# Kernel optimization log

Measured on AMD Instinct MI355X. Metric: run time of the kernel, lower is better.

Reference implementation:

```python
"""Hybrid parallel-head-group backbone block for a latent diffusion / flow-matching generator.

Each of the DEPTH layers runs two adaLN-modulated pre-RMSNorm sub-layers:
  1) ONE combined input projection whose columns are split among four head groups that all read
     the same normalised input, in parallel:
       A: windowed GQA (|t-s| <= 128) with a learned per-head sink logit, banded 128-query blocks
       B: dense bidirectional GQA with RMS-normalised q/k and 2-D axial rotary, 128-query blocks
       C: bidirectional mLSTM (exp input gate, sigmoid forget gate, running-max stabiliser), chunkwise
       D: bidirectional Mamba-2 SSD (grouped B/C, centred depthwise conv on x/B/C, SiLU gate), chunked
     their outputs are concatenated over head groups into ONE output projection;
  2) a dense squared-ReLU MLP.
Context tokens form an un-noised prefix through the same weights, modulated by c_ctx; they only read
context, latent tokens read context + latent (one softmax, or scans started from the context state).

Inputs:  x (BATCH, SEQ, D_MODEL), c (BATCH, D_MODEL), ctx (BATCH, CTX_LEN, D_MODEL), c_ctx (D_MODEL,),
         per-layer weights stacked on a leading DEPTH axis.
Output:  (BATCH, SEQ, D_MODEL) latent stream after the final RMSNorm.
"""
import math
import jax, jax.numpy as jnp
from jax import lax
import numpy as np

D_MODEL = 1024
BATCH = 8
SEQ = 4096
DEPTH = 2

GRID_W = 64
CTX_LEN = 256
HEAD_DIM = 64
GROUP_WIDTH = D_MODEL // 4
D_MIX = 4 * GROUP_WIDTH
BLOCK = 128
WINDOW = 128
A_HEADS = GROUP_WIDTH // HEAD_DIM
A_KV = A_HEADS // 2
B_HEADS = GROUP_WIDTH // HEAD_DIM
B_KV = B_HEADS // 2
C_HEADS = GROUP_WIDTH // HEAD_DIM
C_DK = HEAD_DIM
C_DV = HEAD_DIM
C_CHUNK = 128
M_HEADS = GROUP_WIDTH // HEAD_DIM
M_HEADDIM = HEAD_DIM
M_GROUPS = 2
M_DSTATE = 128
M_CONV = 3
M_CHUNK = 128
M_WIDTH = M_HEADS * M_HEADDIM
CONV_CH = M_WIDTH + 2 * M_GROUPS * M_DSTATE
D_FF = 4 * D_MODEL
ROPE_BASE = 10000.0
EPS = 1e-6
SPLIT_SIZES = (
    A_HEADS * HEAD_DIM, A_KV * HEAD_DIM, A_KV * HEAD_DIM,
    B_HEADS * HEAD_DIM, B_KV * HEAD_DIM, B_KV * HEAD_DIM,
    C_HEADS * C_DK, C_HEADS * C_DK, C_HEADS * C_DV, C_HEADS * C_DV,
    4 * C_HEADS,
    M_WIDTH, M_WIDTH, M_GROUPS * M_DSTATE, M_GROUPS * M_DSTATE,
    2 * M_HEADS,
)
SPLIT_POINTS = tuple(int(s) for s in np.cumsum(SPLIT_SIZES)[:-1])
N_IN = int(sum(SPLIT_SIZES))


def rmsnorm(x, g):
    xf = x.astype(jnp.float32)
    y = xf * lax.rsqrt(jnp.mean(xf * xf, axis=-1, keepdims=True) + EPS)
    return (y * g.astype(jnp.float32)).astype(x.dtype)


def axial_rope_tables(rows, dtype):
    row = jnp.repeat(jnp.arange(rows, dtype=jnp.float32), GRID_W)
    col = jnp.tile(jnp.arange(GRID_W, dtype=jnp.float32), rows)
    half = HEAD_DIM // 2
    inv_freq = ROPE_BASE ** (-jnp.arange(0, half, 2, dtype=jnp.float32) / half)
    ang = jnp.concatenate([row[:, None] * inv_freq, col[:, None] * inv_freq], axis=-1)
    return jnp.cos(ang).astype(dtype), jnp.sin(ang).astype(dtype)


def apply_axial_rope(x, cos, sin):
    half = HEAD_DIM // 2
    quarter = half // 2
    parts = []
    for axis in range(2):
        xa = x[..., axis * half:(axis + 1) * half]
        ca = cos[:, None, axis * quarter:(axis + 1) * quarter]
        sa = sin[:, None, axis * quarter:(axis + 1) * quarter]
        x1, x2 = xa[..., :quarter], xa[..., quarter:]
        parts += [x1 * ca - x2 * sa, x2 * ca + x1 * sa]
    return jnp.concatenate(parts, axis=-1)


def attend(qblk, keys, vals, mask=None, sink=None):
    s = jnp.einsum('bqgrd,bkgd->bgrqk', qblk, keys).astype(jnp.float32)
    if mask is not None:
        s = jnp.where(mask, s, -jnp.inf)
    if sink is not None:
        s_sink = jnp.broadcast_to(sink.astype(jnp.float32)[None, :, :, None, None], s.shape[:-1] + (1,))
        p = jax.nn.softmax(jnp.concatenate([s, s_sink], axis=-1), axis=-1)[..., :-1]
    else:
        p = jax.nn.softmax(s, axis=-1)
    return jnp.einsum('bgrqk,bkgd->bqgrd', p.astype(vals.dtype), vals)


def window_attention(lat, ctxp, sink, cos, sin, need_ctx):
    q, k, v = lat
    qc, kc, vc = ctxp
    bsz, n_tok = q.shape[:2]
    n_ctx = qc.shape[1]
    nb = n_tok // BLOCK
    rep = A_HEADS // A_KV
    scale = HEAD_DIM ** -0.5
    q = apply_axial_rope(q.reshape(bsz, n_tok, A_HEADS, HEAD_DIM), cos, sin) * scale
    k = apply_axial_rope(k.reshape(bsz, n_tok, A_KV, HEAD_DIM), cos, sin)
    v = v.reshape(bsz, n_tok, A_KV, HEAD_DIM)
    kc = kc.reshape(bsz, n_ctx, A_KV, HEAD_DIM)
    vc = vc.reshape(bsz, n_ctx, A_KV, HEAD_DIM)
    sink = sink.reshape(A_KV, rep)

    def band(t):
        tb = t.reshape(bsz, nb, BLOCK, A_KV, HEAD_DIM)
        pad = jnp.zeros_like(tb[:, :1])
        prev = jnp.concatenate([pad, tb[:, :-1]], axis=1)
        nxt = jnp.concatenate([tb[:, 1:], pad], axis=1)
        return jnp.moveaxis(jnp.concatenate([prev, tb, nxt], axis=2), 1, 0)

    qb = jnp.moveaxis(q.reshape(bsz, nb, BLOCK, A_KV, rep, HEAD_DIM), 1, 0)
    blk = jnp.arange(nb)[:, None, None]
    q_pos = blk * BLOCK + jnp.arange(BLOCK)[None, :, None]
    k_pos = (blk - 1) * BLOCK + jnp.arange(3 * BLOCK)[None, None, :]
    band_mask = (jnp.abs(q_pos - k_pos) <= WINDOW) & (k_pos >= 0) & (k_pos < n_tok)
    ctx_mask = jnp.ones((BLOCK, n_ctx), dtype=bool)

    def latent_block(args):
        qblk, kb, vb, m = args
        return attend(qblk, jnp.concatenate([kb, kc], axis=1), jnp.concatenate([vb, vc], axis=1),
                      jnp.concatenate([m, ctx_mask], axis=-1), sink)

    y = lax.map(latent_block, (qb, band(k), band(v), band_mask))
    y = jnp.moveaxis(y, 0, 1).reshape(bsz, n_tok, A_HEADS * HEAD_DIM)
    y_ctx = None
    if need_ctx:
        qch = qc.reshape(bsz, n_ctx, A_KV, rep, HEAD_DIM) * scale
        y_ctx = attend(qch, kc, vc, sink=sink).reshape(bsz, n_ctx, A_HEADS * HEAD_DIM)
    return y, y_ctx


def dense_attention(lat, ctxp, g_q, g_k, cos, sin, need_ctx):
    q, k, v = lat
    qc, kc, vc = ctxp
    bsz, n_tok = q.shape[:2]
    n_ctx = qc.shape[1]
    nb = n_tok // BLOCK
    rep = B_HEADS // B_KV
    scale = HEAD_DIM ** -0.5
    q = apply_axial_rope(rmsnorm(q.reshape(bsz, n_tok, B_HEADS, HEAD_DIM), g_q), cos, sin) * scale
    k = apply_axial_rope(rmsnorm(k.reshape(bsz, n_tok, B_KV, HEAD_DIM), g_k), cos, sin)
    v = v.reshape(bsz, n_tok, B_KV, HEAD_DIM)
    kc = rmsnorm(kc.reshape(bsz, n_ctx, B_KV, HEAD_DIM), g_k)
    vc = vc.reshape(bsz, n_ctx, B_KV, HEAD_DIM)
    keys = jnp.concatenate([kc, k], axis=1)
    vals = jnp.concatenate([vc, v], axis=1)
    qb = jnp.moveaxis(q.reshape(bsz, nb, BLOCK, B_KV, rep, HEAD_DIM), 1, 0)
    y = lax.map(lambda qblk: attend(qblk, keys, vals), qb)
    y = jnp.moveaxis(y, 0, 1).reshape(bsz, n_tok, B_HEADS * HEAD_DIM)
    y_ctx = None
    if need_ctx:
        qch = rmsnorm(qc.reshape(bsz, n_ctx, B_KV, rep, HEAD_DIM), g_q) * scale
        y_ctx = attend(qch, kc, vc).reshape(bsz, n_ctx, B_HEADS * HEAD_DIM)
    return y, y_ctx


def flip_time(t, direction):
    return t[:, ::-1] if direction == 1 else t


def mlstm_chunk_scan(q, k, v, ig, fg, state):
    bsz, n_tok, nh, _ = q.shape
    nc = n_tok // C_CHUNK

    def chunks(t):
        return jnp.moveaxis(t.reshape(bsz, nc, C_CHUNK, *t.shape[2:]), 1, 0)

    logf = jax.nn.log_sigmoid(fg)
    tril = jnp.tril(jnp.ones((C_CHUNK, C_CHUNK), dtype=bool))[None, :, :, None]

    def body(carry, inp):
        c_mat, n_vec, m_prev = carry
        qc, kc, vc, ic, lfc = inp
        b = jnp.cumsum(lfc, axis=1)
        dmat = jnp.where(tril, b[:, :, None, :] - b[:, None, :, :] + ic[:, None, :, :], -jnp.inf)
        m_prior = b + m_prev[:, None, :]
        m_t = jnp.maximum(m_prior, dmat.max(axis=2))
        w = jnp.exp(dmat - m_t[:, :, None, :])
        s = jnp.einsum('bthd,bshd->btsh', qc, kc) * w
        decay_prior = jnp.exp(m_prior - m_t)
        num = jnp.einsum('btsh,bshv->bthv', s, vc) + decay_prior[..., None] * jnp.einsum('bthd,bhvd->bthv', qc, c_mat)
        den = s.sum(axis=2) + decay_prior * jnp.einsum('bthd,bhd->bth', qc, n_vec)
        h = num / jnp.maximum(jnp.abs(den), jnp.exp(-m_t))[..., None]
        b_end = b[:, -1]
        g = b_end[:, None, :] - b + ic
        m_new = jnp.maximum(b_end + m_prev, g.max(axis=1))
        wk = jnp.exp(g - m_new[:, None, :])
        carry_decay = jnp.exp(b_end + m_prev - m_new)
        c_new = carry_decay[..., None, None] * c_mat + jnp.einsum('bsh,bshv,bshd->bhvd', wk, vc, kc)
        n_new = carry_decay[..., None] * n_vec + jnp.einsum('bsh,bshd->bhd', wk, kc)
        return (c_new, n_new, m_new), h

    state, hs = lax.scan(body, state, (chunks(q), chunks(k), chunks(v), chunks(ig), chunks(logf)))
    return jnp.moveaxis(hs, 0, 1).reshape(bsz, n_tok, nh, v.shape[-1]), state


def mlstm_mixer(lat, ctxp, b_i, b_f, g_head, need_ctx):
    f32 = jnp.float32

    def heads(q, k, v, gates):
        bsz, n = q.shape[:2]
        qh = q.reshape(bsz, n, C_HEADS, C_DK).astype(f32) * C_DK ** -0.5
        kh = k.reshape(bsz, n, C_HEADS, C_DK).astype(f32)
        vh = v.reshape(bsz, n, C_HEADS, C_DV).astype(f32)
        g = gates.reshape(bsz, n, 4, C_HEADS).astype(f32)
        ig = g[:, :, 0::2] + b_i.astype(f32)
        fg = g[:, :, 1::2] + b_f.astype(f32)
        return qh, kh, vh, ig, fg

    q, k, v, o, gates = lat
    qc, kc, vc, oc, gatesc = ctxp
    lat_h = heads(q, k, v, gates)
    ctx_h = heads(qc, kc, vc, gatesc)
    bsz = q.shape[0]
    outs_lat, outs_ctx = [], []
    for d in range(2):
        state0 = (jnp.zeros((bsz, C_HEADS, C_DV, C_DK), f32), jnp.zeros((bsz, C_HEADS, C_DK), f32),
                  jnp.zeros((bsz, C_HEADS), f32))
        cq, ck, cv, ci, cf = ctx_h
        hc, st = mlstm_chunk_scan(flip_time(cq, d), flip_time(ck, d), flip_time(cv, d),
                                  flip_time(ci[:, :, d], d), flip_time(cf[:, :, d], d), state0)
        lq, lk, lv, li, lf = lat_h
        hl, _ = mlstm_chunk_scan(flip_time(lq, d), flip_time(lk, d), flip_time(lv, d),
                                 flip_time(li[:, :, d], d), flip_time(lf[:, :, d], d), st)
        outs_lat.append(flip_time(hl, d))
        outs_ctx.append(flip_time(hc, d))

    def finish(h, og):
        b, n = h.shape[:2]
        hn = rmsnorm(h, g_head.reshape(C_HEADS, C_DV)).reshape(b, n, C_HEADS * C_DV)
        return (hn * jax.nn.sigmoid(og.astype(f32))).astype(og.dtype)

    y = finish(outs_lat[0] + outs_lat[1], o)
    y_ctx = finish(outs_ctx[0] + outs_ctx[1], oc) if need_ctx else None
    return y, y_ctx


def depthwise_conv(u, w, b):
    ch = u.shape[-1]
    y = lax.conv_general_dilated(u, w[:, None, :].astype(u.dtype), window_strides=(1,),
                                 padding=[(M_CONV // 2, M_CONV // 2)],
                                 dimension_numbers=('NWC', 'WIO', 'NWC'), feature_group_count=ch)
    return y + b.astype(u.dtype)


def ssd_chunk_scan(x, dt, a, bmat, cmat, h0):
    bsz, n_tok, nh, hp = x.shape
    nc = n_tok // M_CHUNK

    def chunks(t):
        return jnp.moveaxis(t.reshape(bsz, nc, M_CHUNK, *t.shape[2:]), 1, 0)

    tril = jnp.tril(jnp.ones((M_CHUNK, M_CHUNK), dtype=bool))[None, :, :, None]

    def body(h, inp):
        xc, dtc, bc, cc = inp
        cum = jnp.cumsum(dtc * a, axis=1)
        decay = jnp.exp(jnp.where(tril, cum[:, :, None, :] - cum[:, None, :, :], -jnp.inf))
        s = jnp.einsum('bthn,bshn->btsh', cc, bc) * decay * dtc[:, None, :, :]
        y = jnp.einsum('btsh,bshp->bthp', s, xc) + jnp.exp(cum)[..., None] * jnp.einsum('bthn,bhpn->bthp', cc, h)
        w_end = jnp.exp(cum[:, -1:, :] - cum) * dtc
        h_new = jnp.exp(cum[:, -1, :])[:, :, None, None] * h + jnp.einsum('bsh,bshp,bshn->bhpn', w_end, xc, bc)
        return h_new, y

    h_fin, ys = lax.scan(body, h0, (chunks(x), chunks(dt), chunks(bmat), chunks(cmat)))
    return jnp.moveaxis(ys, 0, 1).reshape(bsz, n_tok, nh, hp), h_fin


def mamba_mixer(lat, ctxp, conv_w, conv_b, a_log, dt_bias, d_skip, g_ssm, need_ctx):
    f32 = jnp.float32

    def prep(xm, bm, cm, dt):
        bsz, n = xm.shape[:2]
        u = jax.nn.silu(depthwise_conv(jnp.concatenate([xm, bm, cm], axis=-1), conv_w, conv_b)).astype(f32)
        xs, bs, cs = jnp.split(u, [M_WIDTH, M_WIDTH + M_GROUPS * M_DSTATE], axis=-1)
        rep = M_HEADS // M_GROUPS
        xs = xs.reshape(bsz, n, M_HEADS, M_HEADDIM)
        bs = jnp.repeat(bs.reshape(bsz, n, M_GROUPS, M_DSTATE), rep, axis=2)
        cs = jnp.repeat(cs.reshape(bsz, n, M_GROUPS, M_DSTATE), rep, axis=2)
        dts = jax.nn.softplus(dt.reshape(bsz, n, 2, M_HEADS).astype(f32) + dt_bias.astype(f32))
        return xs, bs, cs, dts

    xm, z, bm, cm, dt = lat
    xmc, zc, bmc, cmc, dtc = ctxp
    lat_p = prep(xm, bm, cm, dt)
    ctx_p = prep(xmc, bmc, cmc, dtc)
    a = -jnp.exp(a_log.astype(f32))
    bsz = xm.shape[0]
    outs_lat, outs_ctx = [], []
    for d in range(2):
        h0 = jnp.zeros((bsz, M_HEADS, M_HEADDIM, M_DSTATE), f32)
        cx, cb, cc, cdt = ctx_p
        yc, st = ssd_chunk_scan(flip_time(cx, d), flip_time(cdt[:, :, d], d), a[d],
                                flip_time(cb, d), flip_time(cc, d), h0)
        lx, lb, lc, ldt = lat_p
        yl, _ = ssd_chunk_scan(flip_time(lx, d), flip_time(ldt[:, :, d], d), a[d],
                               flip_time(lb, d), flip_time(lc, d), st)
        outs_lat.append(flip_time(yl, d))
        outs_ctx.append(flip_time(yc, d))

    def finish(y, xs, zz):
        b, n = zz.shape[:2]
        y = (y + d_skip.astype(f32)[:, None] * xs).reshape(b, n, M_WIDTH)
        return rmsnorm(y * jax.nn.silu(zz.astype(f32)), g_ssm).astype(zz.dtype)

    y = finish(outs_lat[0] + outs_lat[1], lat_p[0], z)
    y_ctx = finish(outs_ctx[0] + outs_ctx[1], ctx_p[0], zc) if need_ctx else None
    return y, y_ctx


def sq_relu_ffn(h, w1, w2):
    return jnp.square(jax.nn.relu(h @ w1)) @ w2


def setup_inputs(seed: int = 0) -> dict:
    key = jax.random.key(seed)
    ks = jax.random.split(key, 26)
    f32 = jnp.float32

    def nrm(k, shape, s):
        return jax.random.normal(k, shape, f32) * s

    dt0 = jnp.exp(jax.random.uniform(ks[18], (DEPTH, 2, M_HEADS), f32, math.log(1e-3), math.log(1e-1)))
    return {
        'x': nrm(ks[0], (BATCH, SEQ, D_MODEL), 1.0),
        'c': nrm(ks[1], (BATCH, D_MODEL), 1.0),
        'ctx': nrm(ks[2], (BATCH, CTX_LEN, D_MODEL), 1.0),
        'c_ctx': nrm(ks[3], (D_MODEL,), 1.0),
        'w_ada': nrm(ks[4], (DEPTH, D_MODEL, 6 * D_MODEL), 0.5 * D_MODEL ** -0.5),
        'b_ada': nrm(ks[5], (DEPTH, 6 * D_MODEL), 0.02),
        'g_norm1': 1.0 + nrm(ks[6], (DEPTH, D_MODEL), 0.02),
        'g_norm2': 1.0 + nrm(ks[7], (DEPTH, D_MODEL), 0.02),
        'w_in': nrm(ks[8], (DEPTH, D_MODEL, N_IN), D_MODEL ** -0.5),
        'sink_a': nrm(ks[9], (DEPTH, A_HEADS), 1.0),
        'g_q_b': 1.0 + nrm(ks[10], (DEPTH, HEAD_DIM), 0.02),
        'g_k_b': 1.0 + nrm(ks[11], (DEPTH, HEAD_DIM), 0.02),
        'b_igate': nrm(ks[12], (DEPTH, 2, C_HEADS), 0.1),
        'b_fgate': jnp.linspace(3.0, 6.0, C_HEADS, dtype=f32)[None, None, :] + nrm(ks[13], (DEPTH, 2, C_HEADS), 0.1),
        'g_mlstm': 1.0 + nrm(ks[14], (DEPTH, C_HEADS * C_DV), 0.02),
        'conv_w': nrm(ks[15], (DEPTH, M_CONV, CONV_CH), M_CONV ** -0.5),
        'conv_b': nrm(ks[16], (DEPTH, CONV_CH), 0.02),
        'a_log': jnp.log(jax.random.uniform(ks[17], (DEPTH, 2, M_HEADS), f32, 1.0, 16.0)),
        'dt_bias': dt0 + jnp.log(-jnp.expm1(-dt0)),
        'd_skip': 1.0 + nrm(ks[19], (DEPTH, M_HEADS), 0.1),
        'g_ssm': 1.0 + nrm(ks[20], (DEPTH, M_WIDTH), 0.02),
        'w_out': nrm(ks[21], (DEPTH, D_MIX, D_MODEL), D_MIX ** -0.5),
        'w_ff1': nrm(ks[22], (DEPTH, D_MODEL, D_FF), D_MODEL ** -0.5),
        'w_ff2': nrm(ks[23], (DEPTH, D_FF, D_MODEL), D_FF ** -0.5),
        'g_final': 1.0 + nrm(ks[24], (D_MODEL,), 0.02),
    }


def reference(x, c, ctx, c_ctx, w_ada, b_ada, g_norm1, g_norm2, w_in, sink_a, g_q_b, g_k_b,
              b_igate, b_fgate, g_mlstm, conv_w, conv_b, a_log, dt_bias, d_skip, g_ssm,
              w_out, w_ff1, w_ff2, g_final):
    n_tok = x.shape[1]
    rows = n_tok // GRID_W
    cos, sin = axial_rope_tables(rows, x.dtype)
    xc = ctx
    for layer in range(DEPTH):
        need_ctx = layer < DEPTH - 1
        mod = jax.nn.silu(c) @ w_ada[layer] + b_ada[layer]
        mod_c = jax.nn.silu(c_ctx) @ w_ada[layer] + b_ada[layer]
        sh1, sc1, gt1, sh2, sc2, gt2 = jnp.split(mod[:, None, :], 6, axis=-1)
        sh1c, sc1c, gt1c, sh2c, sc2c, gt2c = jnp.split(mod_c[None, None, :], 6, axis=-1)

        h = rmsnorm(x, g_norm1[layer]) * (1 + sc1) + sh1
        hc = rmsnorm(xc, g_norm1[layer]) * (1 + sc1c) + sh1c
        p = jnp.split(h @ w_in[layer], SPLIT_POINTS, axis=-1)
        pc = jnp.split(hc @ w_in[layer], SPLIT_POINTS, axis=-1)
        ya, ya_c = window_attention(p[0:3], pc[0:3], sink_a[layer], cos, sin, need_ctx)
        yb, yb_c = dense_attention(p[3:6], pc[3:6], g_q_b[layer], g_k_b[layer], cos, sin, need_ctx)
        ym, ym_c = mlstm_mixer(p[6:11], pc[6:11], b_igate[layer], b_fgate[layer], g_mlstm[layer], need_ctx)
        yd, yd_c = mamba_mixer(p[11:16], pc[11:16], conv_w[layer], conv_b[layer], a_log[layer],
                               dt_bias[layer], d_skip[layer], g_ssm[layer], need_ctx)
        x = x + gt1 * (jnp.concatenate([ya, yb, ym, yd], axis=-1) @ w_out[layer])
        h2 = rmsnorm(x, g_norm2[layer]) * (1 + sc2) + sh2
        x = x + gt2 * sq_relu_ffn(h2, w_ff1[layer], w_ff2[layer])

        if need_ctx:
            xc = xc + gt1c * (jnp.concatenate([ya_c, yb_c, ym_c, yd_c], axis=-1) @ w_out[layer])
            h2c = rmsnorm(xc, g_norm2[layer]) * (1 + sc2c) + sh2c
            xc = xc + gt2c * sq_relu_ffn(h2c, w_ff1[layer], w_ff2[layer])
    return rmsnorm(x, g_final)
```

## Files before the change

### kernel.hip

```cpp
#define MK_LAUNCH_MODE 0
#include <hip/hip_runtime.h>
#include <hip/hip_bf16.h>
#include <hip/hip_cooperative_groups.h>
#include <cstdint>
#include <cstdio>
#include <cmath>
#define GAS __attribute__((address_space(1)))
#define LAS __attribute__((address_space(3)))
namespace mk {
constexpr int NB = 8, T = 4096, NC = 256, RB = T + NC, M = NB * RB, DM = 1024, NP = 3328, DFF = 4096, TPB = RB / 256, NINO = 3096;
constexpr float EPS = 1e-6f, L2E = 1.4426950408889634f;
constexpr float QC2 = 0.125f * 1.4426950408889634f;
typedef unsigned short bf16;
typedef unsigned u32x4 __attribute__((ext_vector_type(4)));
typedef unsigned u32x2 __attribute__((ext_vector_type(2)));
typedef float f32x4 __attribute__((ext_vector_type(4)));
typedef float f32x16 __attribute__((ext_vector_type(16)));
typedef short bf16x8 __attribute__((ext_vector_type(8)));
typedef short s16x4 __attribute__((ext_vector_type(4)));
typedef float f32x2v __attribute__((ext_vector_type(2)));
typedef __bf16 bf16x2v __attribute__((ext_vector_type(2)));

constexpr size_t MiB = 1u << 20;
constexpr size_t WS_CTL = 0, CTL_ZERO_BYTES = 1 * MiB;
constexpr size_t WS_MOD = 1 * MiB;
constexpr size_t WS_CS = 2 * MiB;
constexpr size_t WS_G = 4 * MiB;
constexpr size_t WS_XC = 9 * MiB;
constexpr size_t WS_W = 17 * MiB;
constexpr size_t W_LAYER = (size_t)(NP + DM + DFF + DFF) * 1024 * 2;
constexpr size_t WO_IN = 0, WO_OUT = (size_t)NP * DM * 2, WO_1 = WO_OUT + (size_t)DM * DM * 2, WO_2 = WO_1 + (size_t)DFF * DM * 2;
constexpr size_t WS_H = 66 * MiB;
constexpr size_t WS_P = 134 * MiB;
constexpr size_t WS_Y = 355 * MiB;
constexpr size_t WS_U = WS_P;
constexpr size_t WS_UC = 423 * MiB;
constexpr size_t WS_END = 474 * MiB;
static_assert(WS_W + 2 * W_LAYER <= WS_H && WS_H + (size_t)M * DM * 2 <= WS_P && WS_P + (size_t)M * NP * 2 <= WS_Y && WS_U + (size_t)M * DFF * 2 <= WS_UC && WS_UC + (size_t)M * 768 * 2 <= WS_END, "ws map");
constexpr size_t WS_HC = WS_H, WS_YD = WS_H + (size_t)2 * M * 256 * 2;
constexpr int CW_BAR = 4096;
constexpr int CW_QUEUE = 16384;

__device__ __forceinline__ unsigned cvtpk(float lo, float hi) { f32x2v v = {lo, hi}; bf16x2v b = __builtin_convertvector(v, bf16x2v); return __builtin_bit_cast(unsigned, b); }
__device__ __forceinline__ float bf_lo(unsigned w) { return __uint_as_float(w << 16); }
__device__ __forceinline__ float bf_hi(unsigned w) { return __uint_as_float(w & 0xffff0000u); }
__device__ __forceinline__ float bf2f(bf16 v) { return __uint_as_float(((unsigned)v) << 16); }
__device__ __forceinline__ bf16 f2bf(float f) { return (bf16)(cvtpk(f, 0.f) & 0xffffu); }
__device__ __forceinline__ float wave_sum(float v) {
#pragma unroll
  for (int o = 1; o < 64; o <<= 1) v += __shfl_xor(v, o);
  return v;
}
__device__ __forceinline__ int crow(int r, int hi) { return (r & 3) + 8 * (r >> 2) + 4 * hi; }
__device__ __forceinline__ size_t lat_off(int b, int t) { return ((size_t)b * T + t) * DM; }
__device__ __forceinline__ size_t ctx_off(int b, int j) { return ((size_t)b * NC + j) * DM; }
}
typedef GAS unsigned gu32;
typedef GAS unsigned long long gu64;

#define XB_TMO      128
#define XB_XCNT(j)  (256  + 64 * (j))
#define XB_XSUB(j)  (1280 + 64 * (j))
#define XB_XGEN(j)  (2304 + 64 * (j))
#define XB_TOP      3328
#define XB_TOPGEN   3392
#define XCD_BAR_WORDS 3456
#define XB_SPIN_CAP (1u << 18)

__device__ __forceinline__ unsigned xb_ld(unsigned* p)              { return __hip_atomic_load(p, __ATOMIC_RELAXED, __HIP_MEMORY_SCOPE_AGENT); }
__device__ __forceinline__ unsigned xb_add(unsigned* p, unsigned v) { return __hip_atomic_fetch_add(p, v, __ATOMIC_RELAXED, __HIP_MEMORY_SCOPE_AGENT); }
__device__ __forceinline__ unsigned xb_xcc_id() { return (unsigned)__builtin_amdgcn_s_getreg((3 << 11) | 20) & 0xFu; }
#define XB_SPIN(cond, bar) do { unsigned _sp = 0; while (cond) { __builtin_amdgcn_s_sleep(1); \
    if ((++_sp & 255u) == 0u) { if (xb_ld(&(bar)[XB_TMO])) break; if (_sp > XB_SPIN_CAP) { atomicAdd(&(bar)[XB_TMO], 1u); break; } } } } while (0)

struct XcdBarrier {
    unsigned* bar; unsigned x;
    volatile LAS unsigned* st;
};

__device__ __forceinline__ XcdBarrier xcd_barrier_post(unsigned* bar, volatile LAS unsigned* st) {
    XcdBarrier b; b.bar = bar; b.x = xb_xcc_id(); b.st = st;
    if (threadIdx.x == 0) (void)xb_add(&bar[XB_XCNT(b.x)], 1u);
    return b;
}
__device__ __forceinline__ void xcd_barrier_complete(unsigned* bar, unsigned x, unsigned& nloc, unsigned& nx) {
    const unsigned G = gridDim.x * gridDim.y * gridDim.z;
    unsigned sum, cnt, mine, sp = 0u;
    for (;;) {
        sum = 0u; cnt = 0u; mine = 0u;
#pragma unroll 1
        for (unsigned j = 0; j < 16; ++j) { const unsigned c = xb_ld(&bar[XB_XCNT(j)]); sum += c; cnt += (c > 0u) ? 1u : 0u; mine = (j == x) ? c : mine; }
        if (sum == G) break;
        __builtin_amdgcn_s_sleep(1);
        if ((++sp & 255u) == 0u) { if (xb_ld(&bar[XB_TMO])) break; if (sp > XB_SPIN_CAP) { atomicAdd(&bar[XB_TMO], 1u); break; } }
    }
    nloc = mine > 0u ? mine : 1u; nx = cnt > 0u ? cnt : 1u;
}

__device__ __forceinline__ void xcd_barrier(const XcdBarrier& b) {
    asm volatile("s_waitcnt vmcnt(0)" ::: "memory");
    __syncthreads();
    if (threadIdx.x == 0) {
        unsigned* bar = b.bar;
        __builtin_amdgcn_s_waitcnt(0);
        unsigned nloc = b.st[0], nx = b.st[1];
        if (nloc == 0u) { xcd_barrier_complete(bar, b.x, nloc, nx); b.st[0] = nloc; b.st[1] = nx; }
        const unsigned old = xb_add(&bar[XB_XSUB(b.x)], 1u);
        const unsigned gen = old / nloc;
        if (old + 1u == (gen + 1u) * nloc) {
            __builtin_amdgcn_fence(__ATOMIC_RELEASE, "agent");
            asm volatile("s_waitcnt vmcnt(0)" ::: "memory");
            const unsigned og = xb_add(&bar[XB_TOP], 1u);
            const unsigned tg = og / nx;
            if (og + 1u == (tg + 1u) * nx) xb_add(&bar[XB_TOPGEN], 1u);
            else XB_SPIN(xb_ld(&bar[XB_TOPGEN]) == tg, bar);
            __builtin_amdgcn_fence(__ATOMIC_ACQUIRE, "agent");
            xb_add(&bar[XB_XGEN(b.x)], 1u);
            asm volatile("s_waitcnt vmcnt(0)" ::: "memory");
        } else {
            XB_SPIN(xb_ld(&bar[XB_XGEN(b.x)]) == gen, bar);
            __builtin_amdgcn_fence(__ATOMIC_ACQUIRE, "agent");
            asm volatile("s_waitcnt vmcnt(0)" ::: "memory");
        }
    }
    __syncthreads();
}
namespace pg8 {
#define PG8_LAS __attribute__((address_space(3)))
typedef unsigned short bf16_t;
typedef short bf16x8 __attribute__((ext_vector_type(8)));
typedef float f32x4 __attribute__((ext_vector_type(4)));
typedef unsigned u32x4 __attribute__((ext_vector_type(4)));
constexpr int BM = 256, BK = 64, HALF = 128, HTB = HALF * BK * 2  , STAGE_BYTES = 8 * HTB, NXCD = 8, WGM = 8;

__host__ __device__ __forceinline__ int lds_byte(int r, int c) { const int st = (r >> 4) * 2 + (c >> 5), rr = r & 15, cc = c & 31, ob = rr * 64 + cc * 2; return st * 1024 + (ob ^ (((ob >> 9) & 1) << 5)); }
__host__ __device__ __forceinline__ void stage_rc(int b, int& R, int& C) { const int st = b / 1024, sb = b % 1024, swz = sb ^ (((sb >> 9) & 1) << 5); R = (st >> 1) * 16 + swz / 64; C = (st & 1) * 32 + (swz % 64) / 2; }
__host__ __device__ __forceinline__ int perm32(int rho) { const int n = rho >> 4, i = rho & 15; return 8 * (i >> 2) + 4 * n + (i & 3); }

struct Unit { int pm, pn; };
struct Gemm { const bf16_t* A; const bf16_t* Bt; int M, N, K; };

struct StaticOrder {
    int nM, nN, nwg, G, c;
    __host__ __device__ void init(int M, int N, int G_, int c_) { nM = M / BM; nN = N / BM; nwg = nM * nN; G = G_; c = c_; }
    __host__ __device__ bool next(int i, Unit& u) const {
        const long L = (long)i * G + c; if (L >= nwg) return false;
        int wgid = (int)L; { const int q = nwg / NXCD, r = nwg % NXCD, xcd = wgid % NXCD, off = wgid / NXCD; wgid = (xcd < r ? xcd * (q + 1) : r * (q + 1) + (xcd - r) * q) + off; }
        const int nig = WGM * nN, gid = wgid / nig, fm = gid * WGM, gsz = (nM - fm) < WGM ? (nM - fm) : WGM;
        u.pm = fm + ((wgid % nig) % gsz); u.pn = (wgid % nig) / gsz; return true;
    }
    __device__ __forceinline__ void a_ready(const Unit&) const {}
    __device__ __forceinline__ void done(const Unit&) const {}
};

__device__ __forceinline__ unsigned cvt_pk_bf16(float lo, float hi) { unsigned r; asm volatile("v_cvt_pk_bf16_f32 %0, %1, %2" : "=v"(r) : "v"(lo), "v"(hi)); return r; }
typedef float f32x2 __attribute__((ext_vector_type(2)));
__device__ __forceinline__ f32x2 gelu_pk(f32x2 v) {
    const f32x2 av = __builtin_elementwise_abs(v), d = av * 0.2316418882f + 1.0f;
    f32x2 t; t.x = __builtin_amdgcn_rcpf(d.x); t.y = __builtin_amdgcn_rcpf(d.y);
    f32x2 q = t * 0.5307027145f + (-0.7265760135f); q = q * t + 0.7107068705f; q = q * t + (-0.142248368f); q = q * t + 0.127414796f; q = q * t;
    const f32x2 s = (v * v) * (-0.72134752044f);
    f32x2 e; e.x = __builtin_amdgcn_exp2f(s.x); e.y = __builtin_amdgcn_exp2f(s.y);
    const f32x2 m = v * (q * e), r = v - m;
    f32x2 o; o.x = v.x < 0.f ? m.x : r.x; o.y = v.y < 0.f ? m.y : r.y; return o;
}

template <int ACT  > struct EpiBf16 {
    static constexpr bool PERM = true, AFTER_DRAIN = false; static_assert(ACT == 0 || ACT == 1, "EpiBf16: ACT is 0 (none) or 1 (gelu_pk)");
    bf16_t* O; int ldc; const float* bias; int split_cols; size_t split_stride; float scale0;
    __device__ __forceinline__ void operator()(const f32x4 (&acc)[2][2][4][2], const Unit& u, int wr, int wc, int fr, int fq) const {
        const int row0 = u.pm * BM + wr * 64 + fr; int colt = u.pn * BM; bf16_t* base = O;
        float sc = 1.f; if (split_cols) { const int t = colt / split_cols; base += (size_t)t * split_stride; colt -= t * split_cols; if (t == 0) sc = scale0; }
        const int col0 = colt + wc * 32 + 8 * fq, bcol0 = u.pn * BM + wc * 32 + 8 * fq;
        f32x4 bv[2][2];
#pragma unroll
        for (int bj = 0; bj < 2; ++bj)
#pragma unroll
            for (int n = 0; n < 2; ++n) bv[bj][n] = bias ? *(const f32x4*)(bias + bcol0 + bj * HALF + 4 * n) : (f32x4){0.f, 0.f, 0.f, 0.f};
#pragma unroll
        for (int ai = 0; ai < 2; ++ai)
#pragma unroll
            for (int m = 0; m < 4; ++m) { bf16_t* rowp = base + (size_t)(row0 + ai * HALF + m * 16) * ldc + col0;
#pragma unroll
                for (int bj = 0; bj < 2; ++bj) { f32x4 v0 = acc[ai][bj][m][0] + bv[bj][0], v1 = acc[ai][bj][m][1] + bv[bj][1];
                    if (ACT == 1) { f32x2 a = gelu_pk((f32x2){v0[0], v0[1]}), b = gelu_pk((f32x2){v0[2], v0[3]}), c = gelu_pk((f32x2){v1[0], v1[1]}), d = gelu_pk((f32x2){v1[2], v1[3]});
                        v0 = (f32x4){a.x, a.y, b.x, b.y}; v1 = (f32x4){c.x, c.y, d.x, d.y}; }
                    v0 = v0 * sc; v1 = v1 * sc; u32x4 w; w.x = cvt_pk_bf16(v0[0], v0[1]); w.y = cvt_pk_bf16(v0[2], v0[3]); w.z = cvt_pk_bf16(v1[0], v1[1]); w.w = cvt_pk_bf16(v1[2], v1[3]);
                    *(u32x4*)(rowp + bj * HALF) = w; } }
    }
};
template <class Epi, class Sched, bool ALIGN_EPI = false, bool SP2 = false>
__device__ __forceinline__ void gemm_phase(PG8_LAS unsigned char* lds, const Gemm g, const Sched& S, const Epi& E) {
    int tid_ = threadIdx.x; asm volatile("" : "+v"(tid_));
    const int tid = tid_, wid = __builtin_amdgcn_readfirstlane(tid >> 6), lane = tid & 63, wr = wid >> 2, wc = wid & 3, fr = lane & 15, fq = lane >> 4;
    const int K = g.K, nt = K / BK;
    unsigned voffA[2], voffB[2];
#pragma unroll
    for (int i = 0; i < 2; ++i) { int R, C; stage_rc(tid * 16 + i * 8192, R, C); const int Rb = Epi::PERM ? ((R & ~31) + perm32(R & 31)) : R;
        voffA[i] = (unsigned)(R * K + C) * 2u; voffB[i] = (unsigned)(Rb * K + C) * 2u; }
    const size_t kstep = (size_t)(BK * 2);
    const size_t hstep = (size_t)HALF * K * 2;
    const size_t tstep = 2 * hstep;
    const unsigned ldsw = (unsigned)wid * 1024u;
    const int aoff = lds_byte(wr * 64 + fr, fq * 8), boff = lds_byte(wc * 32 + fr, fq * 8);
#define PG8_SA(b, h) (((b) * 2 + (h)) * HTB)
#define PG8_SB(b, h) ((4 + (b) * 2 + (h)) * HTB)
#define PG8_STAGE(bufoff, gbase, voff) do { _Pragma("unroll") for (int _i = 0; _i < 2; ++_i) \
        __builtin_amdgcn_global_load_lds((const unsigned*)((const char*)(gbase) + (voff)[_i]), (PG8_LAS unsigned*)(lds + (bufoff) + ldsw + _i * 8192), 16, 0, 0); } while (0)
#define PG8_LDA(dst, b, h) do { _Pragma("unroll") for (int m = 0; m < 4; ++m) _Pragma("unroll") for (int k = 0; k < 2; ++k) dst[m][k] = *(const PG8_LAS bf16x8*)(lds + PG8_SA(b, h) + aoff + m * 2048 + k * 1024); } while (0)
#define PG8_LDB(dst, b, h) do { _Pragma("unroll") for (int n = 0; n < 2; ++n) _Pragma("unroll") for (int k = 0; k < 2; ++k) dst[n][k] = *(const PG8_LAS bf16x8*)(lds + PG8_SB(b, h) + boff + n * 2048 + k * 1024); } while (0)
#define PG8_MMA(ai, bj, At, Bt) do { __builtin_amdgcn_s_setprio(1); _Pragma("unroll") for (int m = 0; m < 4; ++m) _Pragma("unroll") for (int n = 0; n < 2; ++n) _Pragma("unroll") for (int k = 0; k < 2; ++k) \
        acc[ai][bj][m][n] = __builtin_amdgcn_mfma_f32_16x16x32_bf16(Bt[n][k], At[m][k], acc[ai][bj][m][n], 0, 0, 0); __builtin_amdgcn_s_setprio(0); } while (0)
#define PG8_WAIT_V(n) asm volatile("s_waitcnt vmcnt(" #n ")" ::: "memory")
#define PG8_WAIT_L(n) asm volatile("s_waitcnt lgkmcnt(" #n ")" ::: "memory")
#define PG8_BAR __builtin_amdgcn_s_barrier()
#define PG8_SCHED __builtin_amdgcn_sched_barrier(0)
    Unit cur, nxt; int ui = 0;
    if (!S.next(0, cur)) return;
    f32x4 acc[2][2][4][2];
#pragma unroll
    for (int a = 0; a < 2; ++a)
#pragma unroll
        for (int b = 0; b < 2; ++b)
#pragma unroll
            for (int m = 0; m < 4; ++m)
#pragma unroll
                for (int n = 0; n < 2; ++n) acc[a][b][m][n] = (f32x4){0.f, 0.f, 0.f, 0.f};
    bf16x8 At[4][2], B0[2][2], B1[2][2];
    const char* cA = (const char*)g.A + (size_t)cur.pm * tstep; const char* cB = (const char*)g.Bt + (size_t)cur.pn * tstep;
    S.a_ready(cur);
    if constexpr (SP2) {
        PG8_STAGE(PG8_SB(0, 0), cB, voffB); PG8_STAGE(PG8_SB(0, 1), cB + hstep, voffB); PG8_STAGE(PG8_SA(0, 0), cA, voffA); PG8_STAGE(PG8_SA(0, 1), cA + hstep, voffA);
        if (wr == 1) PG8_BAR;
        PG8_WAIT_V(2); PG8_BAR;
        PG8_STAGE(PG8_SB(1, 0), cB + kstep, voffB); PG8_STAGE(PG8_SA(1, 0), cA + kstep, voffA); PG8_STAGE(PG8_SB(1, 1), cB + hstep + kstep, voffB);
        PG8_WAIT_V(6); PG8_BAR;
    } else {
        PG8_STAGE(PG8_SB(0, 0), cB, voffB); PG8_STAGE(PG8_SA(0, 0), cA, voffA); PG8_STAGE(PG8_SB(0, 1), cB + hstep, voffB); PG8_STAGE(PG8_SA(0, 1), cA + hstep, voffA);
        if (wr == 1) PG8_BAR;
        PG8_WAIT_V(4); PG8_BAR;
        PG8_STAGE(PG8_SB(1, 0), cB + kstep, voffB); PG8_STAGE(PG8_SA(1, 0), cA + kstep, voffA); PG8_STAGE(PG8_SB(1, 1), cB + hstep + kstep, voffB);
        PG8_WAIT_V(6); PG8_BAR;
    }
    for (;;) {
        const bool has_next = S.next(ui + 1, nxt);
        const char* nA = has_next ? (const char*)g.A + (size_t)nxt.pm * tstep : cA; const char* nB = has_next ? (const char*)g.Bt + (size_t)nxt.pn * tstep : cB;
        for (int t = 0; t < nt; t += 2) {
            const bool last = (t == nt - 2);
            const char* a1 = cA + (size_t)(t + 1) * kstep;
            const char* a2 = last ? nA : cA + (size_t)(t + 2) * kstep; const char* b2 = last ? nB : cB + (size_t)(t + 2) * kstep;
            const char* a3 = a2 + kstep; const char* b3 = b2 + kstep;
            if (last && has_next) S.a_ready(nxt);
            if constexpr (SP2) {
            PG8_LDB(B0, 0, 0); PG8_LDB(B1, 0, 1); PG8_SCHED; PG8_LDA(At, 0, 0); PG8_STAGE(PG8_SA(1, 1), a1 + hstep, voffA);
            PG8_WAIT_V(8); PG8_WAIT_L(0); PG8_BAR; PG8_MMA(0, 0, At, B0); PG8_MMA(0, 1, At, B1); PG8_BAR; PG8_SCHED;
            PG8_LDA(At, 0, 1); PG8_STAGE(PG8_SB(0, 0), b2, voffB); PG8_STAGE(PG8_SB(0, 1), b2 + hstep, voffB); PG8_STAGE(PG8_SA(0, 0), a2, voffA);
            PG8_WAIT_V(8); PG8_WAIT_L(0); PG8_BAR; PG8_MMA(1, 0, At, B0); PG8_MMA(1, 1, At, B1); PG8_BAR; PG8_SCHED;
            PG8_LDB(B0, 1, 0); PG8_LDB(B1, 1, 1); PG8_SCHED; PG8_LDA(At, 1, 0); PG8_STAGE(PG8_SA(0, 1), a2 + hstep, voffA);
            PG8_WAIT_V(8); PG8_WAIT_L(0); PG8_BAR; PG8_MMA(0, 0, At, B0); PG8_MMA(0, 1, At, B1); PG8_BAR; PG8_SCHED;
            PG8_LDA(At, 1, 1); PG8_STAGE(PG8_SB(1, 0), b3, voffB); PG8_STAGE(PG8_SB(1, 1), b3 + hstep, voffB); PG8_STAGE(PG8_SA(1, 0), a3, voffA);
            PG8_WAIT_V(8); PG8_WAIT_L(0); PG8_BAR; PG8_MMA(1, 0, At, B0); PG8_MMA(1, 1, At, B1); PG8_BAR; PG8_SCHED;
            } else {
            PG8_LDB(B0, 0, 0); PG8_SCHED; PG8_LDA(At, 0, 0); PG8_STAGE(PG8_SA(1, 1), a1 + hstep, voffA);
            PG8_WAIT_L(8); PG8_BAR; PG8_WAIT_L(0); PG8_MMA(0, 0, At, B0); PG8_BAR; PG8_SCHED;
            PG8_LDB(B1, 0, 1); PG8_STAGE(PG8_SB(0, 0), b2, voffB);
            PG8_BAR; PG8_WAIT_L(0); PG8_MMA(0, 1, At, B1); PG8_BAR;
            PG8_LDA(At, 0, 1); PG8_STAGE(PG8_SA(0, 0), a2, voffA);
            PG8_BAR; PG8_WAIT_L(0); PG8_MMA(1, 0, At, B0); PG8_BAR; PG8_SCHED;
            PG8_STAGE(PG8_SB(0, 1), b2 + hstep, voffB);
            PG8_WAIT_V(6); PG8_BAR; PG8_MMA(1, 1, At, B1); PG8_BAR;
            PG8_LDB(B0, 1, 0); PG8_SCHED; PG8_LDA(At, 1, 0); PG8_STAGE(PG8_SA(0, 1), a2 + hstep, voffA);
            PG8_WAIT_L(8); PG8_BAR; PG8_WAIT_L(0); PG8_MMA(0, 0, At, B0); PG8_BAR; PG8_SCHED;
            PG8_LDB(B1, 1, 1); PG8_STAGE(PG8_SB(1, 0), b3, voffB);
            PG8_BAR; PG8_WAIT_L(0); PG8_MMA(0, 1, At, B1); PG8_BAR;
            PG8_LDA(At, 1, 1); PG8_STAGE(PG8_SA(1, 0), a3, voffA);
            PG8_BAR; PG8_WAIT_L(0); PG8_MMA(1, 0, At, B0); PG8_BAR; PG8_SCHED;
            PG8_STAGE(PG8_SB(1, 1), b3 + hstep, voffB);
            PG8_WAIT_V(6); PG8_BAR; PG8_MMA(1, 1, At, B1); PG8_BAR;
            }
        }
        if constexpr (ALIGN_EPI) { if (wr == 0) PG8_BAR; }
        if constexpr (!Epi::AFTER_DRAIN) { E(acc, cur, wr, wc, fr, fq); S.done(cur); }
        if (!has_next) break;
#pragma unroll
        for (int a = 0; a < 2; ++a)
#pragma unroll
            for (int b = 0; b < 2; ++b)
#pragma unroll
                for (int m = 0; m < 4; ++m)
#pragma unroll
                    for (int n = 0; n < 2; ++n) acc[a][b][m][n] = (f32x4){0.f, 0.f, 0.f, 0.f};
        cur = nxt; cA = nA; cB = nB; ++ui;
        if constexpr (ALIGN_EPI) { if (wr == 1) PG8_BAR; }
    }
    PG8_WAIT_V(0);
    if constexpr (!ALIGN_EPI) { if (wr == 0) PG8_BAR; }
    PG8_BAR;
    if constexpr (Epi::AFTER_DRAIN) { E.fused(acc, cur, wr, wc, fr, fq, lds, wid, lane); S.done(cur); }
#undef PG8_SA
#undef PG8_SB
#undef PG8_STAGE
#undef PG8_LDA
#undef PG8_LDB
#undef PG8_MMA
#undef PG8_WAIT_V
#undef PG8_WAIT_L
#undef PG8_BAR
#undef PG8_SCHED
}
}
namespace attn_body {
using bf16=__hip_bfloat16;
using bf16x8=__attribute__((ext_vector_type(8)))short;
using s16x4=__attribute__((ext_vector_type(4)))short;
using f32x16=__attribute__((ext_vector_type(16)))float;
using u32x4=__attribute__((ext_vector_type(4)))unsigned;
constexpr int D=64,PQ=3328,PO=1024;
constexpr int NW=8,QBLK=32,QB=QBLK*NW,KVBLK=64;
__device__ __forceinline__ int crow(int r,int hi){return (r&3)+8*(r>>2)+4*hi;}
#define SBAR() __builtin_amdgcn_sched_barrier(0)
__device__ __forceinline__ void wmask(f32x16&p0,f32x16&p1,int dq,int hi){
  const float NEG=-INFINITY; int kb=4*hi;
  #pragma unroll
  for(int r=0;r<16;++r){int kv=kb+(r&3)+8*(r>>2); int d0=dq-kv; if(d0>128||d0<-128)p0[r]=NEG; int d1=d0-32; if(d1>128||d1<-128)p1[r]=NEG;}
}

constexpr int NSLOT=3, SLOTB=8192;
constexpr int LDS_K=0, LDS_V=NSLOT*SLOTB, LDS_WS=2*NSLOT*SLOTB, LDS_OST=LDS_WS+NW*64*4, LDS_BYTES=LDS_OST+NW*4096;
constexpr float C2=0.125f*1.4426950408889634f;
__device__ __forceinline__ void glds16(const void*gsrc,unsigned lds_dst){unsigned keep;
  asm volatile("s_mov_b32 %0, m0\n\ts_mov_b32 m0, %2\n\ts_nop 0\n\tglobal_load_lds_dwordx4 %1, off\n\ts_mov_b32 m0, %0":"=&s"(keep):"v"(gsrc),"s"(lds_dst):"memory");}
__device__ __forceinline__ float max3f(float a,float b,float c){float r;asm("v_max3_f32 %0, %1, %2, %3":"=v"(r):"v"(a),"v"(b),"v"(c));return r;}
__device__ __forceinline__ float max2f(float a,float b){float r;asm("v_max_f32_e32 %0, %1, %2":"=v"(r):"v"(a),"v"(b));return r;}
__device__ __forceinline__ float fadd_s(float a,float b){float r;asm("v_add_f32_e32 %0, %1, %2":"=v"(r):"v"(a),"v"(b));return r;}
__device__ __forceinline__ float fsub_s(float a,float b){float r;asm("v_sub_f32_e32 %0, %1, %2":"=v"(r):"v"(a),"v"(b));return r;}
typedef float f32x2_t __attribute__((ext_vector_type(2))); typedef __bf16 bf16x2_t __attribute__((ext_vector_type(2)));
__device__ __forceinline__ unsigned cvtpk_s(float lo,float hi){f32x2_t v={lo,hi};bf16x2_t b=__builtin_convertvector(v,bf16x2_t);return __builtin_bit_cast(unsigned,b);}
#define WAIT_BAR(N) asm volatile("s_waitcnt vmcnt(" #N ") lgkmcnt(0)\n\ts_barrier":::"memory")

__device__ __forceinline__ void qkt(f32x16&p0,f32x16&p1,const char*Kslot,const bf16x8*qr,const f32x16&negm,int r32,int hi){
  const char*kb=Kslot+hi*1024+r32*16;
  #pragma unroll
  for(int d0=0;d0<4;++d0){
    const bf16x8 b0=*reinterpret_cast<const bf16x8*>(kb+d0*2048);
    const bf16x8 b1=*reinterpret_cast<const bf16x8*>(kb+d0*2048+512);
    if(d0==0){p0=__builtin_amdgcn_mfma_f32_32x32x16_bf16(b0,qr[0],negm,0,0,0);p1=__builtin_amdgcn_mfma_f32_32x32x16_bf16(b1,qr[0],negm,0,0,0);}
    else{p0=__builtin_amdgcn_mfma_f32_32x32x16_bf16(b0,qr[d0],p0,0,0,0);p1=__builtin_amdgcn_mfma_f32_32x32x16_bf16(b1,qr[d0],p1,0,0,0);}}
}
typedef __attribute__((address_space(3))) const char* lds_cptr;
typedef short v4i16_t __attribute__((ext_vector_type(4)));
__device__ __forceinline__ void kload8(bf16x8*kf,lds_cptr kp){
  kf[0]=*(const __attribute__((address_space(3))) bf16x8*)(kp);      kf[1]=*(const __attribute__((address_space(3))) bf16x8*)(kp+512);
  kf[2]=*(const __attribute__((address_space(3))) bf16x8*)(kp+2048); kf[3]=*(const __attribute__((address_space(3))) bf16x8*)(kp+2560);
  kf[4]=*(const __attribute__((address_space(3))) bf16x8*)(kp+4096); kf[5]=*(const __attribute__((address_space(3))) bf16x8*)(kp+4608);
  kf[6]=*(const __attribute__((address_space(3))) bf16x8*)(kp+6144); kf[7]=*(const __attribute__((address_space(3))) bf16x8*)(kp+6656);
}
__device__ __forceinline__ void kload2(bf16x8*kf,lds_cptr kp,int j){ kf[2*j]=*(const __attribute__((address_space(3))) bf16x8*)(kp+j*2048); kf[2*j+1]=*(const __attribute__((address_space(3))) bf16x8*)(kp+j*2048+512); }
__device__ __forceinline__ s16x4 vtr(lds_cptr p){ return __builtin_bit_cast(s16x4,__builtin_amdgcn_ds_read_tr16_b64_v4i16((__attribute__((address_space(3))) v4i16_t*)p)); }
__device__ __forceinline__ float rowmax(const f32x16&p0,const f32x16&p1){
  float a=max3f(p0[0],p0[1],p1[0]),b=max3f(p0[2],p0[3],p1[1]);a=max3f(a,p1[2],p1[3]);
  #pragma unroll
  for(int r=4;r<16;r+=4){a=max3f(a,p0[r],p0[r+1]);b=max3f(b,p0[r+2],p0[r+3]);a=max3f(a,p1[r],p1[r+1]);b=max3f(b,p1[r+2],p1[r+3]);}
  const float m=max2f(a,b);
  auto rr=__builtin_amdgcn_permlane32_swap(__float_as_uint(m),__float_as_uint(m),false,false);
  return max2f(__uint_as_float(rr[0]),__uint_as_float(rr[1]));
}
__device__ __forceinline__ void pv(f32x16*o,int vb,bf16x8 pa0,bf16x8 pa1,bf16x8 pa2,bf16x8 pa3){
  #pragma unroll
  for(int d0=0;d0<2;++d0){s16x4 lo[4],hi[4];
    #pragma unroll
    for(int ks=0;ks<4;++ks){
      asm volatile("ds_read_b64_tr_b16 %0,%1 offset:%c2":"=&v"(lo[ks]):"v"(vb),"i"(d0*4096+ks*1024):"memory");
      asm volatile("ds_read_b64_tr_b16 %0,%1 offset:%c2":"=&v"(hi[ks]):"v"(vb),"i"(d0*4096+ks*1024+512):"memory");}
    asm volatile("s_waitcnt lgkmcnt(0)":::"memory");SBAR();
    #define PK(k) (bf16x8){lo[k][0],lo[k][1],lo[k][2],lo[k][3],hi[k][0],hi[k][1],hi[k][2],hi[k][3]}
    o[d0]=__builtin_amdgcn_mfma_f32_32x32x16_bf16(pa0,PK(0),o[d0],0,0,0);
    o[d0]=__builtin_amdgcn_mfma_f32_32x32x16_bf16(pa1,PK(1),o[d0],0,0,0);
    o[d0]=__builtin_amdgcn_mfma_f32_32x32x16_bf16(pa2,PK(2),o[d0],0,0,0);
    o[d0]=__builtin_amdgcn_mfma_f32_32x32x16_bf16(pa3,PK(3),o[d0],0,0,0);
    #undef PK
  }
}

#ifndef ATTN_STORE16
#define ATTN_STORE16(p,v) (*(u32x4*)(p)=(v))
#endif
template<int THRL,int MODE> __device__ __forceinline__ void attn_unit(const bf16*Q0,const bf16*__restrict__ Kh,const bf16*__restrict__ Vh,bf16*O0,const int NT,const int band_row0,const int qpos0,const int band_s0,const float sink_l2,char*shm){
  int tid_=threadIdx.x; asm volatile("":"+v"(tid_));
  const int tid=tid_,lane=tid&63,r32=lane&31,hi=lane>>5; const int wid=__builtin_amdgcn_readfirstlane(tid>>6);
  const bf16*Qw=Q0+(long)(wid*QBLK)*PQ;
  #define TROW(t) ((MODE==1&&(t)>=4)?(band_row0+((t)-4)*KVBLK):((t)*KVBLK))
  const unsigned lds0=(unsigned)(uintptr_t)shm;
  float*wsf=(float*)(shm+LDS_WS)+wid*64;
  const bf16*ksrc=Kh+(long)lane*PQ+wid*8;
  const bf16*vsrc=Vh+(long)(16*(wid&3)+(lane>>2))*PQ+(wid>>2)*32+(lane&3)*8;
  const unsigned kdst=lds0+LDS_K+wid*1024, vdst=lds0+LDS_V+wid*1024;
  #define DMA_K(t,slot) glds16(ksrc+(long)TROW(t)*PQ,(unsigned)__builtin_amdgcn_readfirstlane(kdst+(slot)))
  #define DMA_V(t,slot) glds16(vsrc+(long)TROW(t)*PQ,(unsigned)__builtin_amdgcn_readfirstlane(vdst+(slot)))
  const int vb0=(int)(lds0+LDS_V)+((lane>>4)&1)*32+(lane&3)*8+(4*hi+((lane&15)>>2))*64;
  const char*Kbase=shm+LDS_K; bf16x8 kf[8];
  const lds_cptr shm3=(lds_cptr)shm; const lds_cptr kp0=shm3+LDS_K+hi*1024+r32*16; const lds_cptr vp0=shm3+LDS_V+((lane>>4)&1)*32+(lane&3)*8+(4*hi+((lane&15)>>2))*64;
  DMA_K(0,0);DMA_V(0,0);DMA_K(1,SLOTB);
  bf16x8 qr[4];
  #pragma unroll
  for(int d0=0;d0<4;++d0)qr[d0]=*reinterpret_cast<const bf16x8*>(&Qw[(long)r32*PQ+d0*16+hi*8]);
  float mhat=0.f,l_reg=0.f;f32x16 o[2];o[0]=f32x16{};o[1]=f32x16{};f32x16 negm=f32x16{};asm volatile("":"+v"(negm));
  const int qrel=wid*QBLK+r32;
  #define CMASK(P0,P1,t) do{ if(MODE==1&&(t)>=4){ wmask(P0,P1,qpos0+qrel-(band_s0+((t)-4)*KVBLK),hi); } }while(0)
  bool resc=false;
  #define START(P0,P1) do{ const float rm=rowmax(P0,P1); resc=false; \
    { const float dl=rm; mhat=fadd_s(mhat,dl); \
      _Pragma("unroll") for(int r=0;r<16;++r){P0[r]=fsub_s(P0[r],dl);P1[r]=fsub_s(P1[r],dl);} \
      _Pragma("unroll") for(int r=0;r<16;++r)negm[r]=-mhat; asm volatile("":"+v"(negm)); } \
    _Pragma("unroll") for(int r=0;r<16;++r)P0[r]=__builtin_amdgcn_exp2f(P0[r]); }while(0)
  #define RESC() do{ if(resc){ asm volatile("s_waitcnt lgkmcnt(0)":::"memory"); \
      _Pragma("unroll") for(int d_=0;d_<2;++d_) _Pragma("unroll") for(int r=0;r<16;++r)o[d_][r]*=wsf[crow(r,hi)]; } }while(0)
  f32x16 pA0,pA1,pB0,pB1;
  int sl_prev=0,sl_cur=0,sl_next=SLOTB;
  #define ROT() do{sl_prev=sl_cur;sl_cur=sl_next;sl_next=(sl_next==(NSLOT-1)*SLOTB)?0:sl_next+SLOTB;}while(0)
  DMA_K(2,2*SLOTB);
  WAIT_BAR(3);
  qkt(pA0,pA1,Kbase,qr,negm,r32,hi);asm volatile("s_nop 15\n\ts_nop 7":"+v"(pA0),"+v"(pA1));CMASK(pA0,pA1,0);
  START(pA0,pA1);
  _Pragma("unroll") for(int r=0;r<16;++r)pA1[r]=__builtin_amdgcn_exp2f(pA1[r]);
  WAIT_BAR(0);
  DMA_K(3,0);DMA_V(1,SLOTB);
  ROT();
  kload8(kf,kp0+sl_cur);
  WAIT_BAR(2);
  s16x4 vlo[8],vhi[8]; u32x4 pw0,pw1,pw2,pw3;
  #define PKW(P,B) cvtpk_s(P[B],P[B+1])
  #define PAF(k) __builtin_bit_cast(bf16x8,pw##k)
  #define VFR(i) (bf16x8){vlo[i][0],vlo[i][1],vlo[i][2],vlo[i][3],vhi[i][0],vhi[i][1],vhi[i][2],vhi[i][3]}
  #define PIN(x) asm volatile("":"+v"(x))
  #define MX3(a,b,c) __builtin_fmaxf(__builtin_fmaxf((a),(b)),(c))
  #define GAPA(MF,A0,A1,A2,A3,W0,W1,PW) do{ MF; sacc+=A0; sacc+=A1; sacc+=A2; sacc+=A3; PIN(sacc); W0; W1; PIN(PW); SBAR(); }while(0)
  #define EX(v) __builtin_amdgcn_exp2f(v)
  #define GAPB(MF,X,B) do{ MF; X[B]=EX(X[B]); X[B+1]=EX(X[B+1]); X[B+2]=EX(X[B+2]); X[B+3]=EX(X[B+3]); PIN(X); SBAR(); }while(0)
  #define VRD(i) do{ vlo[i]=vtr(vp_+(((i)>>2)*4096+((i)&3)*1024)); vhi[i]=vtr(vp_+(((i)>>2)*4096+((i)&3)*1024+512)); }while(0)
  #define KRD(G,j) do{ if(G){ kload2(kf,kp0+sl_next,j); SBAR(); } }while(0)
  #define STEP(C0,C1,P0,P1,t,GK,GV,GL) do{ SBAR(); \
    const lds_cptr vp_=vp0+sl_prev; \
    VRD(0); SBAR(); float sacc=(P0[0]+P0[1]); \
    GAPA(C0=__builtin_amdgcn_mfma_f32_32x32x16_bf16(kf[0],qr[0],negm,0,0,0), P0[2],P0[3],P0[4],P0[5],     pw0[0]=PKW(P0,0), pw0[1]=PKW(P0,2), pw0); \
    VRD(4); SBAR(); GAPA(C1=__builtin_amdgcn_mfma_f32_32x32x16_bf16(kf[1],qr[0],negm,0,0,0), P0[6],P0[7],P0[8],P0[9],     pw0[2]=PKW(P0,4), pw0[3]=PKW(P0,6), pw0); \
    VRD(1); SBAR(); GAPA(C0=__builtin_amdgcn_mfma_f32_32x32x16_bf16(kf[2],qr[1],C0,0,0,0),   P0[10],P0[11],P0[12],P0[13], pw1[0]=PKW(P0,8), pw1[1]=PKW(P0,10), pw1); \
    VRD(5); SBAR(); GAPA(C1=__builtin_amdgcn_mfma_f32_32x32x16_bf16(kf[3],qr[1],C1,0,0,0),   P0[14],P0[15],P1[0],P1[1],   pw1[2]=PKW(P0,12),pw1[3]=PKW(P0,14), pw1); \
    VRD(2); SBAR(); GAPA(C0=__builtin_amdgcn_mfma_f32_32x32x16_bf16(kf[4],qr[2],C0,0,0,0),   P1[2],P1[3],P1[4],P1[5],     pw2[0]=PKW(P1,0), pw2[1]=PKW(P1,2), pw2); \
    VRD(6); SBAR(); GAPA(C1=__builtin_amdgcn_mfma_f32_32x32x16_bf16(kf[5],qr[2],C1,0,0,0),   P1[6],P1[7],P1[8],P1[9],     pw2[2]=PKW(P1,4), pw2[3]=PKW(P1,6), pw2); \
    VRD(3); SBAR(); GAPA(C0=__builtin_amdgcn_mfma_f32_32x32x16_bf16(kf[6],qr[3],C0,0,0,0),   P1[10],P1[11],P1[12],P1[13], pw3[0]=PKW(P1,8), pw3[1]=PKW(P1,10), pw3); \
    VRD(7); SBAR(); GAPA(C1=__builtin_amdgcn_mfma_f32_32x32x16_bf16(kf[7],qr[3],C1,0,0,0),   P1[14],P1[15],0.f,0.f,       pw3[2]=PKW(P1,12),pw3[3]=PKW(P1,14), pw3); \
    l_reg+=sacc; \
    if(GK){DMA_K((t)+3,sl_cur);} if(GV){DMA_V((t)+1,sl_next);} \
    CMASK(C0,C1,t); \
    { float a=MX3(C0[0],C0[1],C1[0]),b=MX3(C0[2],C0[3],C1[1]); a=MX3(a,C1[2],C1[3]); \
      _Pragma("unroll") for(int r=4;r<16;r+=4){a=MX3(a,C0[r],C0[r+1]);b=MX3(b,C0[r+2],C0[r+3]);a=MX3(a,C1[r],C1[r+1]);b=MX3(b,C1[r+2],C1[r+3]);} \
      float rm=__builtin_fmaxf(a,b); { auto rr=__builtin_amdgcn_permlane32_swap(__float_as_uint(rm),__float_as_uint(rm),false,false); rm=__builtin_fmaxf(__uint_as_float(rr[0]),__uint_as_float(rr[1])); } \
      resc=false; \
      if(__builtin_expect(__any(rm>(float)THRL),0)){ const float dl=__builtin_fmaxf(rm,0.f); mhat+=dl; \
        _Pragma("unroll") for(int r=0;r<16;++r){C0[r]-=dl;C1[r]-=dl;} \
        _Pragma("unroll") for(int r=0;r<16;++r)negm[r]=-mhat; asm volatile("":"+v"(negm)); \
        const float f=__builtin_amdgcn_exp2f(-dl); l_reg*=f; if(hi==0)wsf[r32]=f; resc=true; } } \
    SBAR(); \
    GAPB(o[0]=__builtin_amdgcn_mfma_f32_32x32x16_bf16(PAF(0),VFR(0),o[0],0,0,0), C0,0); \
    GAPB(o[1]=__builtin_amdgcn_mfma_f32_32x32x16_bf16(PAF(0),VFR(4),o[1],0,0,0), C0,4); \
    KRD(GL,0); GAPB(o[0]=__builtin_amdgcn_mfma_f32_32x32x16_bf16(PAF(1),VFR(1),o[0],0,0,0), C0,8); \
    KRD(GL,1); GAPB(o[1]=__builtin_amdgcn_mfma_f32_32x32x16_bf16(PAF(1),VFR(5),o[1],0,0,0), C0,12); \
    KRD(GL,2); GAPB(o[0]=__builtin_amdgcn_mfma_f32_32x32x16_bf16(PAF(2),VFR(2),o[0],0,0,0), C1,0); \
    KRD(GL,3); GAPB(o[1]=__builtin_amdgcn_mfma_f32_32x32x16_bf16(PAF(2),VFR(6),o[1],0,0,0), C1,4); \
    GAPB(o[0]=__builtin_amdgcn_mfma_f32_32x32x16_bf16(PAF(3),VFR(3),o[0],0,0,0), C1,8); \
    GAPB(o[1]=__builtin_amdgcn_mfma_f32_32x32x16_bf16(PAF(3),VFR(7),o[1],0,0,0), C1,12); \
    }while(0)
  int t=1;
  for(;t+5<NT;t+=2){
    STEP(pB0,pB1,pA0,pA1,t,true,true,true);     WAIT_BAR(2); RESC(); ROT();
    STEP(pA0,pA1,pB0,pB1,t+1,true,true,true);   WAIT_BAR(2); RESC(); ROT();
  }
  #define ENDW(tt) do{ if((tt)+3<NT){WAIT_BAR(2);} else if((tt)+2<NT){WAIT_BAR(1);} else {WAIT_BAR(0);} }while(0)
  for(;t+1<NT;t+=2){
    STEP(pB0,pB1,pA0,pA1,t,(t+3<NT),(t+1<NT),(t+1<NT));       ENDW(t);   RESC(); ROT();
    STEP(pA0,pA1,pB0,pB1,t+1,(t+4<NT),(t+2<NT),(t+2<NT));     ENDW(t+1); RESC(); ROT();
  }
  STEP(pB0,pB1,pA0,pA1,NT-1,false,false,false); RESC();
  { float sacc=pB0[0]+pB0[1]; _Pragma("unroll") for(int r=2;r<16;++r)sacc+=pB0[r]; _Pragma("unroll") for(int r=0;r<16;++r)sacc+=pB1[r]; l_reg+=sacc;
    pw0=(u32x4){PKW(pB0,0),PKW(pB0,2),PKW(pB0,4),PKW(pB0,6)};pw1=(u32x4){PKW(pB0,8),PKW(pB0,10),PKW(pB0,12),PKW(pB0,14)};pw2=(u32x4){PKW(pB1,0),PKW(pB1,2),PKW(pB1,4),PKW(pB1,6)};pw3=(u32x4){PKW(pB1,8),PKW(pB1,10),PKW(pB1,12),PKW(pB1,14)};
    SBAR(); pv(o,vb0+sl_cur,PAF(0),PAF(1),PAF(2),PAF(3)); }
  #undef PKW
  #undef PAF
  #undef VFR
  #undef PIN
  #undef MX3
  #undef GAPA
  #undef GAPB
  #undef EX
  #undef VRD
  #undef KRD
  #undef STEP
  #undef ENDW
  {auto rr=__builtin_amdgcn_permlane32_swap(__float_as_uint(l_reg),__float_as_uint(l_reg),false,false);l_reg=__uint_as_float(rr[0])+__uint_as_float(rr[1]);}
  if(MODE==1)l_reg+=__builtin_amdgcn_exp2f(sink_l2-mhat);
  if(hi==0)wsf[32+r32]=l_reg;asm volatile("s_waitcnt lgkmcnt(0)":::"memory");
  float rli[16];
  #pragma unroll
  for(int r=0;r<16;++r)rli[r]=__builtin_amdgcn_rcpf(wsf[32+crow(r,hi)]);
  bf16*Ow=O0+(long)(wid*QBLK)*PO;
  { bf16*stg=(bf16*)(shm+LDS_OST)+wid*2048;
    #pragma unroll
    for(int r=0;r<16;++r){const int orow=crow(r,hi);
      #pragma unroll
      for(int d0=0;d0<2;++d0)stg[orow*64+d0*32+r32]=__float2bfloat16(o[d0][r]*rli[r]);}
    asm volatile("s_waitcnt lgkmcnt(0)":::"memory");
    #pragma unroll
    for(int i=0;i<4;++i){const int row=i*8+(lane>>3),ch=lane&7; const u32x4 v=*(const u32x4*)(stg+row*64+ch*8); ATTN_STORE16(Ow+(long)row*PO+ch*8,v);} }
  asm volatile("s_waitcnt lgkmcnt(0)\n\ts_barrier":::"memory");
  #undef DMA_K
  #undef DMA_V
  #undef TROW
  #undef CMASK
  #undef START
  #undef RESC
  #undef ROT
}
constexpr int ATTN_LDS_BYTES=LDS_BYTES;
#undef SBAR
#undef WAIT_BAR
}
namespace scan {
using namespace mk;
template <int NROWS> __device__ __forceinline__ int img_off(int row, int c) { return (((c >> 5) * (NROWS / 16) + (row >> 4)) << 10) + ((row & 15) << 6) + ((c & 31) << 1); }
__device__ __forceinline__ int tlane(int lane) { return ((lane >> 4) & 1) * 32 + (lane & 3) * 8 + (4 * (lane >> 5) + ((lane & 15) >> 2)) * 64; }
__device__ __forceinline__ bf16x8 rfrag(LAS const char* p) { return *(LAS const bf16x8*)p; }
__device__ __forceinline__ s16x4 tr4(LAS const char* p) { return __builtin_bit_cast(s16x4, __builtin_amdgcn_ds_read_tr16_b64_v4i16((LAS s16x4*)p)); }
__device__ __forceinline__ bf16x8 tfrag(LAS const char* p) { const s16x4 lo = tr4(p), hi = tr4(p + 512); return (bf16x8){lo[0], lo[1], lo[2], lo[3], hi[0], hi[1], hi[2], hi[3]}; }
__device__ __forceinline__ bf16x8 pack8(const f32x16& s, int b) {
  u32x4 w; w.x = cvtpk(s[b], s[b + 1]); w.y = cvtpk(s[b + 2], s[b + 3]); w.z = cvtpk(s[b + 4], s[b + 5]); w.w = cvtpk(s[b + 6], s[b + 7]); return __builtin_bit_cast(bf16x8, w);
}
#define MFMA32(a, b, c) __builtin_amdgcn_mfma_f32_32x32x16_bf16(a, b, c, 0, 0, 0)

template <int DK, int DV>
__device__ __forceinline__ void chunk_core(LAS const char* Qm, LAS const char* Km, LAS const char* Vm, LAS const char* Ss, LAS const float* rowexp, LAS const float* colexp, LAS const float* isc,
                                           f32x16& res0, f32x16& res1, int wid, int lane) {
  constexpr int KS = DK / 16, NVT = DV / 32;
  const int tb = wid & 3, vp = wid >> 2, r32 = lane & 31, hh = lane >> 5, tl = tlane(lane);
  constexpr bool HOLDQ = (KS <= 4);
  bf16x8 qf[HOLDQ ? KS : 1];
  if (HOLDQ) {
#pragma unroll
    for (int ks = 0; ks < KS; ++ks) qf[ks] = rfrag(Qm + img_off<128>(32 * tb + r32, 16 * ks + 8 * hh)); }
#define QF(ks) (HOLDQ ? qf[HOLDQ ? (ks) : 0] : rfrag(Qm + img_off<128>(32 * tb + r32, 16 * (ks) + 8 * hh)))
  f32x16 o0 = {}, o1 = {};
  const float re = rowexp[32 * tb + r32];
#pragma unroll 1
  for (int st = 0; st <= tb; ++st) {
    f32x16 s = {};
#pragma unroll
    for (int ks = 0; ks < KS; ++ks) { const bf16x8 kf = rfrag(Km + img_off<128>(32 * st + r32, 16 * ks + 8 * hh)); s = MFMA32(kf, QF(ks), s); }
#pragma unroll
    for (int r = 0; r < 16; ++r) { const int sl = crow(r, hh); float w = __builtin_amdgcn_exp2f(re + colexp[32 * st + sl]); if (st == tb && sl > r32) w = 0.f; s[r] *= w; }
    const bf16x8 pa0 = pack8(s, 0), pa1 = pack8(s, 8);
    { const bf16x8 v0 = tfrag(Vm + ((vp * 8 + 2 * st) << 10) + tl), v1 = tfrag(Vm + ((vp * 8 + 2 * st + 1) << 10) + tl); o0 = MFMA32(pa0, v0, o0); o0 = MFMA32(pa1, v1, o0); }
    if (NVT > 2 && vp == 0) { const bf16x8 v0 = tfrag(Vm + ((2 * 8 + 2 * st) << 10) + tl), v1 = tfrag(Vm + ((2 * 8 + 2 * st + 1) << 10) + tl); o1 = MFMA32(pa0, v0, o1); o1 = MFMA32(pa1, v1, o1); }
  }
  f32x16 i0 = {}, i1 = {};
#pragma unroll
  for (int ks = 0; ks < KS; ++ks) { const bf16x8 sf = rfrag(Ss + img_off<DV>(32 * vp + r32, 16 * ks + 8 * hh)); i0 = MFMA32(QF(ks), sf, i0); }
  if (NVT > 2 && vp == 0) {
#pragma unroll
    for (int ks = 0; ks < KS; ++ks) { const bf16x8 sf = rfrag(Ss + img_off<DV>(64 + r32, 16 * ks + 8 * hh)); i1 = MFMA32(QF(ks), sf, i1); }
  }
#pragma unroll
  for (int r = 0; r < 16; ++r) { const float sc = isc[32 * tb + crow(r, hh)]; res0[r] = o0[r] + sc * i0[r]; res1[r] = o1[r] + sc * i1[r]; }
#undef QF
}
template <int DK, int DV>
__device__ __forceinline__ void state_update(LAS const char* Km, LAS const char* Vw, LAS char* Ss, f32x16& st_acc, float sd, int wid, int lane) {
  constexpr int NVT = DV / 32, NDT = DK / 32;
  if (wid < NVT * NDT) {
    const int vt = wid / NDT, dt_ = wid % NDT, r32 = lane & 31, hh = lane >> 5, tl = tlane(lane);
#pragma unroll
    for (int r = 0; r < 16; ++r) st_acc[r] *= sd;
#pragma unroll
    for (int ks = 0; ks < 8; ++ks) { const bf16x8 af = tfrag(Vw + ((vt * 8 + ks) << 10) + tl), bfr = tfrag(Km + ((dt_ * 8 + ks) << 10) + tl); st_acc = MFMA32(af, bfr, st_acc); }
#pragma unroll
    for (int r = 0; r < 16; ++r) *(LAS bf16*)(Ss + img_off<DV>(32 * vt + crow(r, hh), 32 * dt_ + r32)) = f2bf(st_acc[r]);
  }
}
__device__ __forceinline__ float wscan_add(float x, int lane) {
#pragma unroll
  for (int o = 1; o < 64; o <<= 1) { const float y = __shfl_up(x, o); if (lane >= o) x += y; }
  return x;
}
__device__ __forceinline__ float wscan_max(float x, int lane) {
#pragma unroll
  for (int o = 1; o < 64; o <<= 1) { const float y = __shfl_up(x, o); if (lane >= o) x = fmaxf(x, y); }
  return x;
}
__device__ __forceinline__ void chunk_rows(int cc, int dir, int& row0, int& seg0, int& seglen) {
  if (cc < 2) { const int ci = dir ? 1 - cc : cc; row0 = 128 * ci; seg0 = 0; seglen = NC; }
  else { const int ci = dir ? 31 - (cc - 2) : (cc - 2); row0 = NC + 128 * ci; seg0 = NC; seglen = T; }
}
#define SCAN_BAR() do { asm volatile("s_waitcnt vmcnt(0) lgkmcnt(0)" ::: "memory"); __builtin_amdgcn_s_barrier(); asm volatile("" ::: "memory"); } while (0)

#define SCAN_BAR_L() do { asm volatile("s_waitcnt lgkmcnt(0)" ::: "memory"); __builtin_amdgcn_s_barrier(); asm volatile("" ::: "memory"); } while (0)

__device__ __forceinline__ void mamba_chain(LAS char* lds, const bf16* __restrict__ UC, const float* __restrict__ G, const float* __restrict__ a_log, bf16* __restrict__ YD, int b, int h, int dir) {
  int tid_ = threadIdx.x; asm volatile("" : "+v"(tid_));
  const int tid = tid_, lane = tid & 63, wid = __builtin_amdgcn_readfirstlane(tid >> 6), g = h >> 1;
  LAS char* Qm = lds; LAS char* Km = lds + 32768; LAS char* Vm = lds + 65536; LAS char* Vw = lds + 81920; LAS char* Ss = lds + 98304;
  LAS float* rowexp = (LAS float*)(lds + 114688); LAS float* colexp = rowexp + 128; LAS float* isc = rowexp + 256; LAS float* vw = rowexp + 384; LAS float* misc = rowexp + 512;
  for (int i = tid; i < 16384 / 4; i += 512) ((LAS unsigned*)Ss)[i] = 0u;
  f32x16 st_acc = {};
  const float a = -__expf(a_log[dir * 4 + h]);
  const size_t rowb = (size_t)b * RB;
  u32x4 pc[10]; float dtn[2] = {0.f, 0.f};
#define MAMBA_LOAD(cc_) do { int row0_, seg0_, seglen_; chunk_rows((cc_), dir, row0_, seg0_, seglen_); int tq_ = tid; asm volatile("" : "+v"(tq_)); \
    _Pragma("unroll") for (int k = 0; k < 10; ++k) { const int task = tq_ + 512 * k, io = task / 40, cg = task % 40; \
      const int ucol = cg < 8 ? h * 64 + cg * 8 : (cg < 24 ? 256 + g * 128 + (cg - 8) * 8 : 512 + g * 128 + (cg - 24) * 8); \
      pc[k] = *(const u32x4*)(UC + (rowb + row0_ + io) * 768 + ucol); } \
    if (wid == 0) { _Pragma("unroll") for (int e = 0; e < 2; ++e) { const int i = 2 * lane + e, io = dir ? 127 - i : i; dtn[e] = G[(rowb + row0_ + io) * 32 + 16 + dir * 4 + h]; } } } while (0)
  MAMBA_LOAD(0);
  SCAN_BAR();
#pragma unroll 1
  for (int cc = 0; cc < 34; ++cc) {
    int row0, seg0, seglen; chunk_rows(cc, dir, row0, seg0, seglen);
    if (wid == 0) {
      float cum2[2];
      const float p0 = dtn[0] * a, p1 = p0 + dtn[1] * a; const float inc = wscan_add(p1, lane); const float exc = inc - p1;
      cum2[0] = exc + p0; cum2[1] = exc + p1; const float cend = __shfl(inc, 63);
#pragma unroll
      for (int e = 0; e < 2; ++e) { const int i = 2 * lane + e; rowexp[i] = cum2[e] * L2E; colexp[i] = -cum2[e] * L2E + __builtin_amdgcn_logf(dtn[e]); isc[i] = __builtin_amdgcn_exp2f(cum2[e] * L2E); vw[i] = __builtin_amdgcn_exp2f((cend - cum2[e]) * L2E) * dtn[e]; }
      if (lane == 0) misc[0] = __builtin_amdgcn_exp2f(cend * L2E);
    }
    SCAN_BAR_L();
    int tw_ = tid; asm volatile("" : "+v"(tw_));
#pragma unroll
    for (int k = 0; k < 10; ++k) {
      const int task = tw_ + 512 * k, io = task / 40, cg = task % 40, i = dir ? 127 - io : io;
      if (cg < 8) { const float s = vw[i]; u32x4 pw;
#pragma unroll
        for (int e = 0; e < 4; ++e) pw[e] = cvtpk(bf_lo(pc[k][e]) * s, bf_hi(pc[k][e]) * s);
        *(LAS u32x4*)(Vm + img_off<128>(i, cg * 8)) = pc[k]; *(LAS u32x4*)(Vw + img_off<128>(i, cg * 8)) = pw; }
      else if (cg < 24) *(LAS u32x4*)(Km + img_off<128>(i, (cg - 8) * 8)) = pc[k];
      else *(LAS u32x4*)(Qm + img_off<128>(i, (cg - 24) * 8)) = pc[k];
    }
    SCAN_BAR_L();
    if (cc + 1 < 34) MAMBA_LOAD(cc + 1);
    f32x16 res0, res1; chunk_core<128, 64>(Qm, Km, Vm, Ss, rowexp, colexp, isc, res0, res1, wid, lane);
    { const int tb = wid & 3, vp = wid >> 2, r32 = lane & 31, hh = lane >> 5;
#pragma unroll
      for (int r = 0; r < 16; ++r) { const int t = 32 * tb + crow(r, hh), io = dir ? 127 - t : t; YD[((size_t)dir * M + rowb + row0 + io) * 256 + h * 64 + 32 * vp + r32] = f2bf(res0[r]); } }
    const float sd = misc[0];
    SCAN_BAR_L();
    state_update<128, 64>(Km, Vw, Ss, st_acc, sd, wid, lane);
  }
#undef MAMBA_LOAD
  SCAN_BAR();
}

__device__ __forceinline__ void mlstm_chain(LAS char* lds, const bf16* __restrict__ P, const float* __restrict__ G, bf16* __restrict__ HC, int b, int h, int dir) {
  int tid_ = threadIdx.x; asm volatile("" : "+v"(tid_));
  const int tid = tid_, lane = tid & 63, wid = __builtin_amdgcn_readfirstlane(tid >> 6);
  LAS char* Qm = lds; LAS char* Km = lds + 16384; LAS char* Vm = lds + 32768; LAS char* Vw = lds + 57344; LAS char* Ss = lds + 81920;
  LAS float* rowexp = (LAS float*)(lds + 94208); LAS float* colexp = rowexp + 128; LAS float* isc = rowexp + 256; LAS float* vw = rowexp + 384; LAS float* emn = rowexp + 512; LAS float* den = rowexp + 640; LAS float* misc = rowexp + 768;
  for (int i = tid; i < 12288 / 4; i += 512) ((LAS unsigned*)Ss)[i] = 0u;
  f32x16 st_acc = {};
  float m_prev = 0.f;
  const size_t rowb = (size_t)b * RB;
  const int io = tid >> 2, part = tid & 3, i = dir ? 127 - io : io;
  u32x4 q0, q1, k0, k1, v0, v1; float ign[2] = {0.f, 0.f}, lfn[2] = {0.f, 0.f};
#define MLSTM_LOAD(cc_) do { int row0_, seg0_, seglen_; chunk_rows((cc_), dir, row0_, seg0_, seglen_); \
    const bf16* pr = P + (rowb + row0_ + io) * NP + h * 64 + part * 16; \
    q0 = *(const u32x4*)(pr + 1024); q1 = *(const u32x4*)(pr + 1024 + 8); k0 = *(const u32x4*)(pr + 1280); k1 = *(const u32x4*)(pr + 1280 + 8); v0 = *(const u32x4*)(pr + 1536); v1 = *(const u32x4*)(pr + 1536 + 8); \
    if (wid == 0) { _Pragma("unroll") for (int e = 0; e < 2; ++e) { const int ii = 2 * lane + e, ioo = dir ? 127 - ii : ii; const float* gr = G + (rowb + row0_ + ioo) * 32; ign[e] = gr[(2 * dir) * 4 + h]; lfn[e] = gr[(2 * dir + 1) * 4 + h]; } } } while (0)
  MLSTM_LOAD(0);
  SCAN_BAR();
#pragma unroll 1
  for (int cc = 0; cc < 34; ++cc) {
    int row0, seg0, seglen; chunk_rows(cc, dir, row0, seg0, seglen);
    if (wid == 0) {
      float bb[2], aa[2], mm[2];
      const float p1 = lfn[0] + lfn[1]; const float inc = wscan_add(p1, lane); const float exc = inc - p1;
      bb[0] = exc + lfn[0]; bb[1] = exc + p1; aa[0] = ign[0] - bb[0]; aa[1] = ign[1] - bb[1];
      const float q1m = fmaxf(aa[0], aa[1]); const float incm = wscan_max(q1m, lane); float excm = __shfl_up(incm, 1); if (lane == 0) excm = -INFINITY;
      mm[0] = fmaxf(m_prev, fmaxf(excm, aa[0])); mm[1] = fmaxf(m_prev, fmaxf(excm, q1m));
      const float b_end = __shfl(bb[1], 63), mm_end = __shfl(mm[1], 63);
#pragma unroll
      for (int e = 0; e < 2; ++e) { const int ii = 2 * lane + e; rowexp[ii] = -mm[e] * L2E; colexp[ii] = aa[e] * L2E; isc[ii] = __builtin_amdgcn_exp2f((m_prev - mm[e]) * L2E); emn[ii] = __builtin_amdgcn_exp2f(-(bb[e] + mm[e]) * L2E); vw[ii] = __builtin_amdgcn_exp2f((aa[e] - mm_end) * L2E); }
      if (lane == 0) misc[0] = __builtin_amdgcn_exp2f((m_prev - mm_end) * L2E);
      m_prev = b_end + mm_end;
    }
    SCAN_BAR_L();
    {
      const float s = vw[i];
      u32x4 qa, qb, va, vb;
#pragma unroll
      for (int e = 0; e < 4; ++e) { qa[e] = cvtpk(bf_lo(q0[e]) * 0.125f, bf_hi(q0[e]) * 0.125f); qb[e] = cvtpk(bf_lo(q1[e]) * 0.125f, bf_hi(q1[e]) * 0.125f);
        va[e] = cvtpk(bf_lo(v0[e]) * s, bf_hi(v0[e]) * s); vb[e] = cvtpk(bf_lo(v1[e]) * s, bf_hi(v1[e]) * s); }
      const int o0 = img_off<128>(i, part * 16), o1 = img_off<128>(i, part * 16 + 8);
      *(LAS u32x4*)(Qm + o0) = qa; *(LAS u32x4*)(Qm + o1) = qb; *(LAS u32x4*)(Km + o0) = k0; *(LAS u32x4*)(Km + o1) = k1;
      *(LAS u32x4*)(Vm + o0) = v0; *(LAS u32x4*)(Vm + o1) = v1; *(LAS u32x4*)(Vw + o0) = va; *(LAS u32x4*)(Vw + o1) = vb;
      const int o2 = img_off<128>(i, 64 + part * 8);
      const unsigned one = part == 0 ? 0x3f80u : 0u, wkb = part == 0 ? (cvtpk(s, 0.f) & 0xffffu) : 0u;
      *(LAS u32x4*)(Vm + o2) = (u32x4){one, 0u, 0u, 0u}; *(LAS u32x4*)(Vw + o2) = (u32x4){wkb, 0u, 0u, 0u};
    }
    SCAN_BAR_L();
    if (cc + 1 < 34) MLSTM_LOAD(cc + 1);
    f32x16 res0, res1; chunk_core<64, 96>(Qm, Km, Vm, Ss, rowexp, colexp, isc, res0, res1, wid, lane);
    const int tb = wid & 3, vp = wid >> 2, r32 = lane & 31, hh = lane >> 5;
    if (vp == 0 && r32 == 0) {
#pragma unroll
      for (int r = 0; r < 16; ++r) den[32 * tb + crow(r, hh)] = res1[r];
    }
    const float sd = misc[0];
    float em[16];
#pragma unroll
    for (int r = 0; r < 16; ++r) em[r] = emn[32 * tb + crow(r, hh)];
    SCAN_BAR_L();
#pragma unroll
    for (int r = 0; r < 16; ++r) { const int t = 32 * tb + crow(r, hh), ioo = dir ? 127 - t : t; const float dn = fmaxf(fabsf(den[t]), em[r]);
      HC[((size_t)dir * M + rowb + row0 + ioo) * 256 + h * 64 + 32 * vp + r32] = f2bf(res0[r] / dn); }
    state_update<64, 96>(Km, Vw, Ss, st_acc, sd, wid, lane);
  }
#undef MLSTM_LOAD
  SCAN_BAR();
}
#undef MFMA32
}
namespace pg8 {
typedef float f32x4e __attribute__((ext_vector_type(4)));
struct EpiInProj {
    static constexpr bool PERM = true, AFTER_DRAIN = false;
    bf16_t* O; float* G;
    __device__ __forceinline__ void operator()(const f32x4 (&acc)[2][2][4][2], const Unit& u, int wr, int wc, int fr, int fq) const {
        const int row0 = u.pm * BM + wr * 64 + fr, col0 = u.pn * BM + wc * 32 + 8 * fq;
#pragma unroll
        for (int ai = 0; ai < 2; ++ai)
#pragma unroll
            for (int m = 0; m < 4; ++m) { bf16_t* rowp = O + (size_t)(row0 + ai * HALF + m * 16) * 3328 + col0;
#pragma unroll
                for (int bj = 0; bj < 2; ++bj) { const f32x4 v0 = acc[ai][bj][m][0], v1 = acc[ai][bj][m][1];
                    u32x4 w; w.x = cvt_pk_bf16(v0[0], v0[1]); w.y = cvt_pk_bf16(v0[2], v0[3]); w.z = cvt_pk_bf16(v1[0], v1[1]); w.w = cvt_pk_bf16(v1[2], v1[3]);
                    *(u32x4*)(rowp + bj * HALF) = w; } }
        if (u.pn == 12 && wc == 0) {
#pragma unroll
            for (int ai = 0; ai < 2; ++ai)
#pragma unroll
                for (int m = 0; m < 4; ++m) { float* gp = G + (size_t)(row0 + ai * HALF + m * 16) * 32 + 8 * fq; *(f32x4*)gp = acc[ai][0][m][0]; *(f32x4*)(gp + 4) = acc[ai][0][m][1]; }
        }
    }
};
struct EpiRelu2 {
    static constexpr bool PERM = true, AFTER_DRAIN = false;
    bf16_t* O;
    __device__ __forceinline__ void operator()(const f32x4 (&acc)[2][2][4][2], const Unit& u, int wr, int wc, int fr, int fq) const {
        const int row0 = u.pm * BM + wr * 64 + fr, col0 = u.pn * BM + wc * 32 + 8 * fq;
#pragma unroll
        for (int ai = 0; ai < 2; ++ai)
#pragma unroll
            for (int m = 0; m < 4; ++m) { bf16_t* rowp = O + (size_t)(row0 + ai * HALF + m * 16) * 4096 + col0;
#pragma unroll
                for (int bj = 0; bj < 2; ++bj) { f32x4 v0 = acc[ai][bj][m][0], v1 = acc[ai][bj][m][1];
#pragma unroll
                    for (int e = 0; e < 4; ++e) { const float a = v0[e] > 0.f ? v0[e] : 0.f, b = v1[e] > 0.f ? v1[e] : 0.f; v0[e] = a * a; v1[e] = b * b; }
                    u32x4 w; w.x = cvt_pk_bf16(v0[0], v0[1]); w.y = cvt_pk_bf16(v0[2], v0[3]); w.z = cvt_pk_bf16(v1[0], v1[1]); w.w = cvt_pk_bf16(v1[2], v1[3]);
                    *(u32x4*)(rowp + bj * HALF) = w; } }
    }
};
struct EpiResid {
    static constexpr bool PERM = false, AFTER_DRAIN = false;
    const float* xin_lat; const float* xin_ctx; float* xout_lat; float* xout_ctx; const float* mod; int gate_off; float gsign;
    __device__ __forceinline__ void operator()(const f32x4 (&acc)[2][2][4][2], const Unit& u, int wr, int wc, int fr, int fq) const {
        const int b = u.pm / 17, tp = u.pm % 17;
        const float* xin; float* xout; const float* gate;
        if (tp == 0) { xin = xin_ctx + (size_t)b * 256 * 1024; xout = xout_ctx + (size_t)b * 256 * 1024; gate = mod + 8 * 6144 + gate_off; }
        else { const size_t o = ((size_t)b * 4096 + (size_t)(tp - 1) * 256) * 1024; xin = xin_lat + o; xout = xout_lat + o; gate = mod + b * 6144 + gate_off; }
        const int col0 = u.pn * BM + wc * 32 + 4 * fq;
#pragma unroll
        for (int bj = 0; bj < 2; ++bj)
#pragma unroll
            for (int n = 0; n < 2; ++n) { const int cc = col0 + bj * HALF + n * 16; const f32x4 gv = *(const f32x4*)(gate + cc) * gsign;
#pragma unroll
                for (int ai = 0; ai < 2; ++ai)
#pragma unroll
                    for (int m = 0; m < 4; ++m) { const size_t off = (size_t)(ai * HALF + wr * 64 + m * 16 + fr) * 1024 + cc; const f32x4 bs = *(const f32x4*)(xin + off); *(f32x4*)(xout + off) = bs + gv * acc[ai][bj][m][n]; }
                asm volatile("" ::: "memory"); }
    }
};
struct LatentOrder {
    StaticOrder base;
    __host__ __device__ void init(int N, int G_, int c_) { base.init(128 * 256, N, G_, c_); }
    __device__ __forceinline__ bool next(int i, Unit& u) const { if (!base.next(i, u)) return false; u.pm = (u.pm >> 4) * 17 + 1 + (u.pm & 15); return true; }
    __device__ __forceinline__ void a_ready(const Unit&) const {}
    __device__ __forceinline__ void done(const Unit&) const {}
};
}

namespace mk {
constexpr int NWAVES = 8;
constexpr int RING_OFF = 0, RING_BYTES = 131072, LDSCTL_OFF = RING_BYTES, MISC_OFF = LDSCTL_OFF + 320, LDS_BYTES = 147456;
#define RLX_AGENT __ATOMIC_RELAXED, __HIP_MEMORY_SCOPE_AGENT

struct Args {
  const float* in[25]; float* out; unsigned char* ws; int ph_lo, ph_hi, n_layers, use_cg; int rep[12];
};
enum { I_X = 0, I_C, I_CTX, I_CCTX, I_WADA, I_BADA, I_GN1, I_GN2, I_WIN, I_SINK, I_GQ, I_GK, I_BI, I_BF, I_GML, I_CW, I_CB, I_ALOG, I_DTB, I_DSK, I_GSSM, I_WOUT, I_W1, I_W2, I_GFIN };

template <class F> __device__ __forceinline__ void transpose_item(const float* W, int K, int N, bf16* WT, LAS float* scr, int item, int nblk, int lane, F srccol) {
  const int kb = item / nblk, nb = item % nblk, k0 = 64 * kb, n0 = 32 * nb;
  const int sc = srccol(n0 + (lane & 31));
#pragma unroll 8
  for (int i = 0; i < 32; ++i) { const int kk = 2 * i + (lane >> 5); scr[kk * 33 + (lane & 31)] = sc >= 0 ? W[(size_t)(k0 + kk) * N + sc] : 0.f; }
  asm volatile("s_waitcnt lgkmcnt(0)" ::: "memory");
  const int c = lane & 7;
#pragma unroll
  for (int j = 0; j < 4; ++j) { const int n = (lane >> 3) + 8 * j; const LAS float* s = scr + (8 * c) * 33 + n;
    u32x4 o; o.x = cvtpk(s[0 * 33], s[1 * 33]); o.y = cvtpk(s[2 * 33], s[3 * 33]); o.z = cvtpk(s[4 * 33], s[5 * 33]); o.w = cvtpk(s[6 * 33], s[7 * 33]);
    *(u32x4*)(WT + (size_t)(n0 + n) * K + k0 + 8 * c) = o; }
  asm volatile("s_waitcnt lgkmcnt(0)" ::: "memory");
}
__device__ __forceinline__ int win_srccol(int n) { return n < 2048 ? n : (n < 3072 ? n + 16 : (n < 3088 ? n - 1024 : (n < 3096 ? n : -1))); }

__device__ __forceinline__ void norm_row(const float* xrow, const float* g, const float* shv, const float* scv, bf16* orow, int lane) {
  const f32x4* xr = (const f32x4*)xrow + lane; f32x4 v[4]; float s = 0.f;
#pragma unroll
  for (int j = 0; j < 4; ++j) { v[j] = xr[64 * j]; s += (v[j].x * v[j].x + v[j].y * v[j].y) + (v[j].z * v[j].z + v[j].w * v[j].w); }
  const float rs = rsqrtf(wave_sum(s) * (1.f / DM) + EPS);
  unsigned long long* o8 = (unsigned long long*)orow + lane;
#pragma unroll
  for (int j = 0; j < 4; ++j) { const f32x4 gg = ((const f32x4*)g)[64 * j + lane], sh = ((const f32x4*)shv)[64 * j + lane], sc = ((const f32x4*)scv)[64 * j + lane];
    const f32x4 y = v[j] * rs * gg * (sc + 1.f) + sh;
    o8[64 * j] = (unsigned long long)cvtpk(y.x, y.y) | ((unsigned long long)cvtpk(y.z, y.w) << 32); }
}

__device__ __forceinline__ void attn_item(int idx, const bf16* P, bf16* Y, const float* sink, char* shm) {
  using attn_body::attn_unit; typedef attn_body::bf16 abf;
  bool isA; int b, hq, qrow, NT, band_row0 = 0, qpos0 = 0, band_s0 = 0;
  if (idx < 1024) { isA = idx >= 512; const int id = idx & 511; b = id >> 6; hq = (id >> 4) & 3; const int q0 = (id & 15) * 256; qrow = NC + q0; NT = 68;
    if (isA) { const int s_lo = q0 - 128 > 0 ? q0 - 128 : 0, s_hi = q0 + 384 < T ? q0 + 384 : T; NT = 4 + (s_hi - s_lo) / 64; band_row0 = NC + s_lo; qpos0 = q0; band_s0 = s_lo; } }
  else { const int id = idx - 1024; isA = id >= 32; b = (id & 31) >> 2; hq = id & 3; qrow = 0; NT = 4; }
  const int g = hq >> 1; const size_t rowb = (size_t)b * RB; const int cq = isA ? 0 : 512, ck = isA ? 256 : 768, cv = isA ? 384 : 896, cy = isA ? 0 : 256;
  const abf* Q0 = (const abf*)(P + (rowb + qrow) * NP + cq + hq * 64); const abf* Kh = (const abf*)(P + rowb * NP + ck + g * 64); const abf* Vh = (const abf*)(P + rowb * NP + cv + g * 64);
  abf* O0 = (abf*)(Y + (rowb + qrow) * DM + cy + hq * 64);
#ifndef MK_NO_B
  if (!isA) attn_unit<8, 0>(Q0, Kh, Vh, O0, NT, 0, 0, 0, 0.f, shm);
#endif
#ifndef MK_NO_A
  if (isA) attn_unit<8, 1>(Q0, Kh, Vh, O0, NT, band_row0, qpos0, band_s0, sink[hq] * L2E, shm);
#endif
}

__global__ void __launch_bounds__(NWAVES * 64, 2) mk_fwd(Args args) {
  extern __shared__ __attribute__((aligned(16))) unsigned char lds_raw[];
  LAS unsigned char* lds = (LAS unsigned char*)lds_raw;
  volatile LAS unsigned* MISC = (volatile LAS unsigned*)(lds + MISC_OFF);
  const int tid0 = threadIdx.x, wave = __builtin_amdgcn_readfirstlane(tid0 >> 6);
  const int G = gridDim.x; const int bx = blockIdx.x; const int vcu = (G % 8 == 0) ? (bx % 8) * (G / 8) + bx / 8 : bx;
  for (int u = tid0; u < (LDS_BYTES - LDSCTL_OFF) / 4; u += NWAVES * 64) ((LAS unsigned*)(lds + LDSCTL_OFF))[u] = 0u;
  __syncthreads();
  if (tid0 < 25) ((volatile LAS unsigned long long*)(lds + MISC_OFF + 256))[tid0] = (unsigned long long)(uintptr_t)args.in[tid0];
  __syncthreads();
  XcdBarrier bar = xcd_barrier_post(((unsigned*)(args.ws + WS_CTL)) + CW_BAR, MISC + 8);
#ifndef MK_PHSEL
#define MK_PHSEL 0xFFFF
#endif
#ifndef MK_PROBE_NOCHAIN
#define MK_PROBE_NOCHAIN 0
#endif
#define AIN(k) ((const float*)(GAS const float*)(uintptr_t)(((unsigned long long)(unsigned)__builtin_amdgcn_readfirstlane((int)MISC[64 + 2 * (k) + 1]) << 32) | (unsigned long long)(unsigned)__builtin_amdgcn_readfirstlane((int)MISC[64 + 2 * (k)])))
#define PH_PROLOG int tid = threadIdx.x; asm volatile("" : "+v"(tid)); const int lane = tid & 63; (void)lane; GAS unsigned char* wsg_ = (GAS unsigned char*)args.ws; asm volatile("" : "+s"(wsg_)); unsigned char* wsp = (unsigned char*)wsg_;
  const int gw = vcu * NWAVES + wave, NGW = G * NWAVES;

  const int nph = 1 + 9 * args.n_layers + 1;
#pragma unroll 1
  for (int ph = args.ph_lo; ph < args.ph_hi; ++ph) {
  int kind, l = 0;
  if (ph == 0) kind = 0; else if (ph == nph - 1) kind = 10; else { l = (ph - 1) / 9; kind = 1 + (ph - 1) % 9; }
  if (kind == 0) { PH_PROLOG if ((MK_PHSEL >> 0) & 1) for (int rp = 0; rp < args.rep[0]; ++rp) {
    {
      if (vcu >= G - 24) {
        LAS float* sc = (LAS float*)(lds + RING_OFF);
        for (int i = tid; i < 9 * DM; i += NWAVES * 64) { const int j = i / DM, k = i % DM; const float v = j < 8 ? AIN(I_C)[j * DM + k] : AIN(I_CCTX)[k]; sc[i] = v / (1.f + __expf(-v)); }
        __syncthreads();
        const int o = (vcu - (G - 24)) * 512 + tid;
        const int l = o / 6144, n = o % 6144; const float* w = AIN(I_WADA) + (size_t)l * DM * 6144 + n;
        float acc[9];
#pragma unroll
        for (int j = 0; j < 9; ++j) acc[j] = 0.f;
        for (int k = 0; k < DM; ++k) { const float wv = w[(size_t)k * 6144];
#pragma unroll
          for (int j = 0; j < 9; ++j) acc[j] += sc[j * DM + k] * wv; }
        const float bb = AIN(I_BADA)[l * 6144 + n];
#pragma unroll
        for (int j = 0; j < 9; ++j) ((float*)(wsp + WS_MOD))[(size_t)(l * 9 + j) * 6144 + n] = acc[j] + bb;
        __syncthreads();
      }
      for (int i = gw * 64 + lane; i < T * 32; i += NGW * 64) { const int t = i >> 5, e = i & 31, fi = e & 15; const float invf = __builtin_amdgcn_exp2f(-(float)fi * (13.287712379549449f / 16.f));
        const float ang = (float)(e < 16 ? (t >> 6) : (t & 63)) * invf; ((float*)(wsp + WS_CS))[i] = __cosf(ang); ((float*)(wsp + WS_CS))[T * 32 + i] = __sinf(ang); }
      LAS float* scr = (LAS float*)(lds + RING_OFF + 40960 + wave * 8704);
      constexpr int I_IN = 16 * 104, I_OUT = 16 * 32, I_1 = 16 * 128, I_2 = 64 * 32, I_L = I_IN + I_OUT + I_1 + I_2;
      for (int it = gw; it < 2 * I_L; it += NGW) {
        const int l = it / I_L; int r = it % I_L; unsigned char* wl = (wsp) + WS_W + (size_t)l * W_LAYER;
        if (r < I_IN) { transpose_item(AIN(I_WIN) + (size_t)l * DM * NINO, DM, NINO, (bf16*)(wl + WO_IN), scr, r, 104, lane, [](int n) { return win_srccol(n); }); continue; } r -= I_IN;
        if (r < I_OUT) { transpose_item(AIN(I_WOUT) + (size_t)l * DM * DM, DM, DM, (bf16*)(wl + WO_OUT), scr, r, 32, lane, [](int n) { return n; }); continue; } r -= I_OUT;
        if (r < I_1) { transpose_item(AIN(I_W1) + (size_t)l * DM * DFF, DM, DFF, (bf16*)(wl + WO_1), scr, r, 128, lane, [](int n) { return n; }); continue; } r -= I_1;
        transpose_item(AIN(I_W2) + (size_t)l * DFF * DM, DFF, DM, (bf16*)(wl + WO_2), scr, r, 32, lane, [](int n) { return n; });
      }
    }
  } }

  {
    if (kind == 1) { PH_PROLOG if ((MK_PHSEL >> 1) & 1) for (int rp = 0; rp < args.rep[1]; ++rp) {
      for (int m = gw; m < M; m += NGW) { const int b = m / RB, r = m % RB; const bool isc = r < NC;
        const float* xr = isc ? (l == 0 ? AIN(I_CTX) : (const float*)(wsp + WS_XC)) + ctx_off(b, r) : (l == 0 ? AIN(I_X) : (const float*)args.out) + lat_off(b, r - NC); const float* mr = (((float*)(wsp + WS_MOD)) + (size_t)l * 9 * 6144) + (isc ? 8 : b) * 6144;
        norm_row(xr, AIN(I_GN1) + l * DM, mr, mr + 1024, ((bf16*)(wsp + WS_H)) + (size_t)m * DM, lane); }
    } }
    if (kind == 2) { PH_PROLOG if ((MK_PHSEL >> 2) & 1) for (int rp = 0; rp < args.rep[2]; ++rp) {
      { pg8::Gemm g{((bf16*)(wsp + WS_H)), (const bf16*)((wsp + WS_W + (size_t)l * W_LAYER) + WO_IN), M, NP, DM}; pg8::StaticOrder S; S.init(M, NP, G, bx);
        pg8::EpiInProj E{((bf16*)(wsp + WS_P)), ((float*)(wsp + WS_G))}; pg8::gemm_phase<pg8::EpiInProj, pg8::StaticOrder, true, true>(lds + RING_OFF, g, S, E); }
    } }
    if (kind == 3) { PH_PROLOG if ((MK_PHSEL >> 3) & 1) for (int rp = 0; rp < args.rep[3]; ++rp) {
      { const float* gq = AIN(I_GQ) + l * 64; const float* gk = AIN(I_GK) + l * 64; const float* cw = AIN(I_CW) + l * 3 * 768; const float* cb = AIN(I_CB) + l * 768;
        bf16* Pq = ((bf16*)(wsp + WS_P)); bf16* UCb = ((bf16*)(wsp + WS_UC)); float* Gp = ((float*)(wsp + WS_G)); const float* cst = ((const float*)(wsp + WS_CS));
        const int hw = 2 * gw + (lane >> 5), l32 = lane & 31, which = hw % 3, j = l32 & 7, slot = 4 * which + (l32 >> 3);
        const int blk = slot < 6 ? slot : slot + 2;
        const bool isq = slot < 4 || (slot >= 6 && slot < 10), isB = slot >= 6;
        const float* gv = isq ? gq : gk; float gn[8];
#pragma unroll
        for (int e = 0; e < 8; ++e) gn[e] = gv[8 * j + e];
        const int cch = 256 * which + 8 * l32, pcol = (which == 0 ? 2048 : (which == 1 ? 2560 : 2816)) + 8 * l32;
        f32x4 w0[2], w1[2], w2[2], bb[2];
#pragma unroll
        for (int q = 0; q < 2; ++q) { w0[q] = *(const f32x4*)(cw + cch + 4 * q); w1[q] = *(const f32x4*)(cw + 768 + cch + 4 * q); w2[q] = *(const f32x4*)(cw + 1536 + cch + 4 * q); bb[q] = *(const f32x4*)(cb + cch + 4 * q); }
        const float bgate = l32 < 16 ? (((l32 >> 2) & 1) ? AIN(I_BF)[l * 8 + (l32 >> 3) * 4 + (l32 & 3)] : AIN(I_BI)[l * 8 + (l32 >> 3) * 4 + (l32 & 3)]) : (l32 < 24 ? AIN(I_DTB)[l * 8 + (l32 - 16)] : 0.f);
        if (hw < 4095)
        for (int m = hw / 3; m < M; m += 1365) { const int r = m % RB;
          { bf16* p = Pq + (size_t)m * NP + blk * 64 + 8 * j; const u32x4 w = *(const u32x4*)p; float x[8] = {bf_lo(w.x), bf_hi(w.x), bf_lo(w.y), bf_hi(w.y), bf_lo(w.z), bf_hi(w.z), bf_lo(w.w), bf_hi(w.w)};
            if (isB) { float ss = 0.f;
#pragma unroll
              for (int e = 0; e < 8; ++e) ss += x[e] * x[e];
              ss += __shfl_xor(ss, 1); ss += __shfl_xor(ss, 2); ss += __shfl_xor(ss, 4); const float rs = rsqrtf(ss * (1.f / 64.f) + EPS);
#pragma unroll
              for (int e = 0; e < 8; ++e) x[e] = x[e] * rs * gn[e]; }
            if (r >= NC) { const int t = r - NC; const float* cp = cst + t * 32 + (j >> 2) * 16 + (j & 1) * 8; const f32x4 c0 = *(const f32x4*)cp, c1 = *(const f32x4*)(cp + 4), s0 = *(const f32x4*)(cp + T * 32), s1 = *(const f32x4*)(cp + T * 32 + 4);
              const float cc[8] = {c0[0], c0[1], c0[2], c0[3], c1[0], c1[1], c1[2], c1[3]}, sn[8] = {s0[0], s0[1], s0[2], s0[3], s1[0], s1[1], s1[2], s1[3]};
#pragma unroll
              for (int e = 0; e < 8; ++e) { const float other = __shfl_xor(x[e], 2); x[e] = (j & 2) ? x[e] * cc[e] + other * sn[e] : x[e] * cc[e] - other * sn[e]; } }
            if (isq) {
#pragma unroll
              for (int e = 0; e < 8; ++e) x[e] *= QC2; }
            *(u32x4*)p = (u32x4){cvtpk(x[0], x[1]), cvtpk(x[2], x[3]), cvtpk(x[4], x[5]), cvtpk(x[6], x[7])}; }
          { const int seg0 = r < NC ? 0 : NC, seglen = r < NC ? NC : T, sl = r - seg0; const bf16* px = Pq + (size_t)m * NP + pcol; const u32x4 z4 = {0u, 0u, 0u, 0u};
            const u32x4 xm = sl > 0 ? *(const u32x4*)(px - NP) : z4, x0 = *(const u32x4*)px, xp = sl + 1 < seglen ? *(const u32x4*)(px + NP) : z4; float u[8];
#pragma unroll
            for (int e = 0; e < 4; ++e) { const int q = e >> 1, o = (e & 1) * 2;
              const float y0 = bb[q][o] + w0[q][o] * bf_lo(xm[e]) + w1[q][o] * bf_lo(x0[e]) + w2[q][o] * bf_lo(xp[e]);
              const float y1 = bb[q][o + 1] + w0[q][o + 1] * bf_hi(xm[e]) + w1[q][o + 1] * bf_hi(x0[e]) + w2[q][o + 1] * bf_hi(xp[e]);
              u[2 * e] = y0 / (1.f + __expf(-y0)); u[2 * e + 1] = y1 / (1.f + __expf(-y1)); }
            *(u32x4*)(UCb + (size_t)m * 768 + cch) = (u32x4){cvtpk(u[0], u[1]), cvtpk(u[2], u[3]), cvtpk(u[4], u[5]), cvtpk(u[6], u[7])}; }
          if (which == 0 && l32 < 24) { float* gp = Gp + (size_t)m * 32 + l32; const float v = *gp + bgate; float o;
            if (l32 < 16) o = ((l32 >> 2) & 1) ? fminf(v, 0.f) - __logf(1.f + __expf(-fabsf(v))) : v; else o = v > 20.f ? v : __logf(1.f + __expf(v));
            *gp = o; }
        } }
    } }
    if (kind == 4) { PH_PROLOG if ((MK_PHSEL >> 4) & 1) for (int rp = 0; rp < args.rep[4]; ++rp) {
      {
#ifndef MK_NO_MAMBA
        if (bx < 64 && (rp == 0 || !MK_PROBE_NOCHAIN)) scan::mamba_chain((LAS char*)lds, ((bf16*)(wsp + WS_UC)), ((float*)(wsp + WS_G)), AIN(I_ALOG) + l * 8, ((bf16*)(wsp + WS_YD)), bx >> 3, (bx >> 1) & 3, bx & 1);
#endif
#ifndef MK_NO_MLSTM
        if (bx >= 64 && bx < 128 && (rp == 0 || !MK_PROBE_NOCHAIN)) { const int c = bx - 64; scan::mlstm_chain((LAS char*)lds, ((bf16*)(wsp + WS_P)), ((float*)(wsp + WS_G)), ((bf16*)(wsp + WS_HC)), c >> 3, (c >> 1) & 3, c & 1); }
#endif
        const int nunits = (l == 1) ? 1024 : 1088;
        for (;;) {
          if (tid == 0) MISC[16] = __hip_atomic_fetch_add(((unsigned*)(wsp + WS_CTL)) + CW_QUEUE + 64 * (l * 4 + rp), 1u, RLX_AGENT);
          __syncthreads(); const int idx = __builtin_amdgcn_readfirstlane((int)MISC[16]); __syncthreads();
          if (idx >= nunits) break;
          attn_item(idx, ((bf16*)(wsp + WS_P)), ((bf16*)(wsp + WS_Y)), AIN(I_SINK) + l * 4, (char*)lds_raw + RING_OFF);
        } }
    } }
    if (kind == 5) { PH_PROLOG if ((MK_PHSEL >> 5) & 1) for (int rp = 0; rp < args.rep[5]; ++rp) {
      { const float* gml = AIN(I_GML) + l * 256; const float* gss = AIN(I_GSSM) + l * 256; const float* dsk = AIN(I_DSK) + l * 4;
        for (int m = gw; m < M; m += NGW) { const int r = m % RB; if ((l == 1) && r < NC) continue;
          const int c0 = 4 * lane;
          { const u32x2 a = *(const u32x2*)(((bf16*)(wsp + WS_HC)) + (size_t)m * 256 + c0), bq = *(const u32x2*)(((bf16*)(wsp + WS_HC)) + ((size_t)M + m) * 256 + c0);
            float hs[4] = {bf_lo(a.x) + bf_lo(bq.x), bf_hi(a.x) + bf_hi(bq.x), bf_lo(a.y) + bf_lo(bq.y), bf_hi(a.y) + bf_hi(bq.y)};
            float ss = hs[0] * hs[0] + hs[1] * hs[1] + hs[2] * hs[2] + hs[3] * hs[3];
            ss += __shfl_xor(ss, 1); ss += __shfl_xor(ss, 2); ss += __shfl_xor(ss, 4); ss += __shfl_xor(ss, 8);
            const float rs = rsqrtf(ss * (1.f / 64.f) + EPS); const u32x2 ow = *(const u32x2*)(((bf16*)(wsp + WS_P)) + (size_t)m * NP + 1792 + c0); const f32x4 gg = *(const f32x4*)(gml + c0);
            const float o4[4] = {bf_lo(ow.x), bf_hi(ow.x), bf_lo(ow.y), bf_hi(ow.y)}; float y[4];
#pragma unroll
            for (int e = 0; e < 4; ++e) y[e] = hs[e] * rs * gg[e] / (1.f + __expf(-o4[e]));
            *(u32x2*)(((bf16*)(wsp + WS_Y)) + (size_t)m * DM + 512 + c0) = (u32x2){cvtpk(y[0], y[1]), cvtpk(y[2], y[3])}; }
          { const u32x2 a = *(const u32x2*)(((bf16*)(wsp + WS_YD)) + (size_t)m * 256 + c0), bq = *(const u32x2*)(((bf16*)(wsp + WS_YD)) + ((size_t)M + m) * 256 + c0);
            const u32x2 xw = *(const u32x2*)(((bf16*)(wsp + WS_UC)) + (size_t)m * 768 + c0); const float xs4[4] = {bf_lo(xw.x), bf_hi(xw.x), bf_lo(xw.y), bf_hi(xw.y)};
            const u32x2 zw = *(const u32x2*)(((bf16*)(wsp + WS_P)) + (size_t)m * NP + 2304 + c0); const float z4[4] = {bf_lo(zw.x), bf_hi(zw.x), bf_lo(zw.y), bf_hi(zw.y)};
            const float ys[4] = {bf_lo(a.x) + bf_lo(bq.x), bf_hi(a.x) + bf_hi(bq.x), bf_lo(a.y) + bf_lo(bq.y), bf_hi(a.y) + bf_hi(bq.y)};
            const float dk = dsk[lane >> 4]; float v[4]; float ss = 0.f;
#pragma unroll
            for (int e = 0; e < 4; ++e) { v[e] = (ys[e] + dk * xs4[e]) * (z4[e] / (1.f + __expf(-z4[e]))); ss += v[e] * v[e]; }
            const float rs = rsqrtf(wave_sum(ss) * (1.f / 256.f) + EPS); const f32x4 gg = *(const f32x4*)(gss + c0);
            *(u32x2*)(((bf16*)(wsp + WS_Y)) + (size_t)m * DM + 768 + c0) = (u32x2){cvtpk(v[0] * rs * gg[0], v[1] * rs * gg[1]), cvtpk(v[2] * rs * gg[2], v[3] * rs * gg[3])}; }
        } }
    } }
    if (kind == 6) { PH_PROLOG if ((MK_PHSEL >> 6) & 1) for (int rp = 0; rp < args.rep[6]; ++rp) {
      { pg8::Gemm g{((bf16*)(wsp + WS_Y)), (const bf16*)((wsp + WS_W + (size_t)l * W_LAYER) + WO_OUT), M, DM, DM}; pg8::EpiResid E{(l == 0 ? AIN(I_X) : (const float*)args.out), (l == 0 ? AIN(I_CTX) : (const float*)(wsp + WS_XC)), (args.out), ((float*)(wsp + WS_XC)), (((float*)(wsp + WS_MOD)) + (size_t)l * 9 * 6144), 2048, (rp & 1) ? -1.f : 1.f};
        if (!(l == 1)) { pg8::StaticOrder S; S.init(M, DM, G, bx); pg8::gemm_phase<pg8::EpiResid, pg8::StaticOrder, true, true>(lds + RING_OFF, g, S, E); }
        else { pg8::LatentOrder S; S.init(DM, G, bx); pg8::gemm_phase<pg8::EpiResid, pg8::LatentOrder, true, true>(lds + RING_OFF, g, S, E); } }
    } }
    if (kind == 7) { PH_PROLOG if ((MK_PHSEL >> 7) & 1) for (int rp = 0; rp < args.rep[7]; ++rp) {
      for (int m = gw; m < M; m += NGW) { const int b = m / RB, r = m % RB; const bool isc = r < NC; if ((l == 1) && isc) continue;
        const float* xr = isc ? ((float*)(wsp + WS_XC)) + ctx_off(b, r) : (args.out) + lat_off(b, r - NC); const float* mr = (((float*)(wsp + WS_MOD)) + (size_t)l * 9 * 6144) + (isc ? 8 : b) * 6144;
        norm_row(xr, AIN(I_GN2) + l * DM, mr + 3072, mr + 4096, ((bf16*)(wsp + WS_H)) + (size_t)m * DM, lane); }
    } }
    if (kind == 8) { PH_PROLOG if ((MK_PHSEL >> 8) & 1) for (int rp = 0; rp < args.rep[8]; ++rp) {
      { pg8::Gemm g{((bf16*)(wsp + WS_H)), (const bf16*)((wsp + WS_W + (size_t)l * W_LAYER) + WO_1), M, DFF, DM}; pg8::EpiRelu2 E{((bf16*)(wsp + WS_U))};
        if (!(l == 1)) { pg8::StaticOrder S; S.init(M, DFF, G, bx); pg8::gemm_phase<pg8::EpiRelu2, pg8::StaticOrder, true, true>(lds + RING_OFF, g, S, E); }
        else { pg8::LatentOrder S; S.init(DFF, G, bx); pg8::gemm_phase<pg8::EpiRelu2, pg8::LatentOrder, true, true>(lds + RING_OFF, g, S, E); } }
    } }
    if (kind == 9) { PH_PROLOG if ((MK_PHSEL >> 9) & 1) for (int rp = 0; rp < args.rep[9]; ++rp) {
      { pg8::Gemm g{((bf16*)(wsp + WS_U)), (const bf16*)((wsp + WS_W + (size_t)l * W_LAYER) + WO_2), M, DM, DFF}; pg8::EpiResid E{(args.out), ((float*)(wsp + WS_XC)), (args.out), ((float*)(wsp + WS_XC)), (((float*)(wsp + WS_MOD)) + (size_t)l * 9 * 6144), 5120, (rp & 1) ? -1.f : 1.f};
        if (!(l == 1)) { pg8::StaticOrder S; S.init(M, DM, G, bx); pg8::gemm_phase<pg8::EpiResid, pg8::StaticOrder, true, true>(lds + RING_OFF, g, S, E); }
        else { pg8::LatentOrder S; S.init(DM, G, bx); pg8::gemm_phase<pg8::EpiResid, pg8::LatentOrder, true, true>(lds + RING_OFF, g, S, E); } }
    } }
  }
  if (kind == 10) { PH_PROLOG if ((MK_PHSEL >> 10) & 1) for (int rp = 0; rp < args.rep[10]; ++rp) {
    { const float* gf = AIN(I_GFIN);
      for (int m = gw; m < NB * T; m += NGW) { f32x4* xr = (f32x4*)((args.out) + (size_t)m * DM) + lane; f32x4 v[4]; float s = 0.f;
#pragma unroll
        for (int j = 0; j < 4; ++j) { v[j] = xr[64 * j]; s += (v[j].x * v[j].x + v[j].y * v[j].y) + (v[j].z * v[j].z + v[j].w * v[j].w); }
        const float rs = rsqrtf(wave_sum(s) * (1.f / DM) + EPS);
#pragma unroll
        for (int j = 0; j < 4; ++j) xr[64 * j] = v[j] * rs * ((const f32x4*)gf)[64 * j + lane]; } }
  } }
  if (ph + 1 < args.ph_hi) { if (args.use_cg && ph == args.ph_lo) cooperative_groups::this_grid().sync(); else xcd_barrier(bar); }
  }
#undef PH_PROLOG
#undef AIN
}
constexpr int N_PHASES = 1 + 2 * 9 + 1;

static void launch(void* const* d_in, float* out, void* d_ws, hipStream_t stream, int n_launch_mode  , int n_layers) {
  static int grid = 0;
  if (grid == 0) {
    int dev = 0, cus = 0, per_cu = 0;
    (void)hipGetDevice(&dev); (void)hipDeviceGetAttribute(&cus, hipDeviceAttributeMultiprocessorCount, dev);
    (void)hipFuncSetAttribute((const void*)mk_fwd, hipFuncAttributeMaxDynamicSharedMemorySize, LDS_BYTES);
    (void)hipOccupancyMaxActiveBlocksPerMultiprocessor(&per_cu, (const void*)mk_fwd, NWAVES * 64, LDS_BYTES);
    (void)hipGetLastError();
    if (per_cu < 1) fprintf(stderr, "mk: occupancy query says %d blocks per CU\n", per_cu);
    grid = cus;
  }
  (void)hipMemsetAsync((char*)d_ws + WS_CTL, 0, CTL_ZERO_BYTES, stream);
  Args a{}; for (int i = 0; i < 25; ++i) a.in[i] = (const float*)d_in[i];
  a.out = out; a.ws = (unsigned char*)d_ws; a.n_layers = n_layers;
  for (int k = 0; k < 12; ++k) a.rep[k] = 1;
#ifdef MK_REP_MASK
  for (int k = 0; k < 12; ++k) if ((MK_REP_MASK >> k) & 1) a.rep[k] = MK_REP_N;
#endif
  const int nph = 1 + n_layers * 9 + 1;
  if (n_launch_mode == 0) {
    a.ph_lo = 0; a.ph_hi = nph; a.use_cg = 1;
    void* kargs[] = {&a};
    hipError_t e = hipLaunchCooperativeKernel((const void*)mk_fwd, dim3(grid), dim3(NWAVES * 64), kargs, LDS_BYTES, stream);
    if (e != hipSuccess) { fprintf(stderr, "mk: cooperative launch failed (%s), plain launch instead\n", hipGetErrorName(e)); (void)hipGetLastError(); a.use_cg = 0; hipLaunchKernelGGL(mk_fwd, dim3(grid), dim3(NWAVES * 64), LDS_BYTES, stream, a); }
  }
  else for (int p = 0; p < nph; ++p) { a.ph_lo = p; a.ph_hi = p + 1; hipLaunchKernelGGL(mk_fwd, dim3(grid), dim3(NWAVES * 64), LDS_BYTES, stream, a); }
  const hipError_t le = hipPeekAtLastError(); if (le != hipSuccess) fprintf(stderr, "mk: launch failed: %s\n", hipGetErrorName(le));
}
}
extern "C" void kernel_launch(void* const* d_in, const int* in_sizes, int n_in, void* d_out, int out_size, void* d_ws, size_t ws_size, hipStream_t stream) {
  mk::launch(d_in, (float*)d_out, d_ws, stream, MK_LAUNCH_MODE, 2);
}
```

Before: 3.405 ms.

## Split-K context-row GEMM tiles into fp32 slabs and fuse reduction into norm phase

For layer 0, the context-row tiles of the output projection and FFN-down GEMMs are moved out of the main tile order. They are split along K into 8 slices, and each slice writes fp32 partials into a workspace slab. The following norm phase sums the slabs, applies the gate and residual, and writes the context stream. The aim is to spread the small context work over more workgroups and remove the tail of the static tile order. The mamba chunk loader is also restructured into per-role loads, the LDS image layout gets an XOR swizzle to avoid bank conflicts in transposed reads, and wave-to-tile assignment is mirrored. The change adds extra fp32 slab traffic and probe macros.

```diff
diff --git a/kernel.hip b/kernel.hip
--- a/kernel.hip
+++ b/kernel.hip
@@ -35,7 +35,8 @@
 constexpr size_t WS_Y = 355 * MiB;
 constexpr size_t WS_U = WS_P;
 constexpr size_t WS_UC = 423 * MiB;
-constexpr size_t WS_END = 474 * MiB;
+constexpr size_t WS_SLAB = WS_UC;
+constexpr size_t WS_END = 487 * MiB;
 static_assert(WS_W + 2 * W_LAYER <= WS_H && WS_H + (size_t)M * DM * 2 <= WS_P && WS_P + (size_t)M * NP * 2 <= WS_Y && WS_U + (size_t)M * DFF * 2 <= WS_UC && WS_UC + (size_t)M * 768 * 2 <= WS_END, "ws map");
 constexpr size_t WS_HC = WS_H, WS_YD = WS_H + (size_t)2 * M * 256 * 2;
 constexpr int CW_BAR = 4096;
@@ -138,7 +139,7 @@
 __host__ __device__ __forceinline__ int perm32(int rho) { const int n = rho >> 4, i = rho & 15; return 8 * (i >> 2) + 4 * n + (i & 3); }
 
 struct Unit { int pm, pn; };
-struct Gemm { const bf16_t* A; const bf16_t* Bt; int M, N, K; };
+struct Gemm { const bf16_t* A; const bf16_t* Bt; int M, N, K, ld; };
 
 struct StaticOrder {
     int nM, nN, nwg, G, c;
@@ -193,13 +194,13 @@
 __device__ __forceinline__ void gemm_phase(PG8_LAS unsigned char* lds, const Gemm g, const Sched& S, const Epi& E) {
     int tid_ = threadIdx.x; asm volatile("" : "+v"(tid_));
     const int tid = tid_, wid = __builtin_amdgcn_readfirstlane(tid >> 6), lane = tid & 63, wr = wid >> 2, wc = wid & 3, fr = lane & 15, fq = lane >> 4;
-    const int K = g.K, nt = K / BK;
+    const int K = g.K, nt = K / BK, LD = g.ld;
     unsigned voffA[2], voffB[2];
 #pragma unroll
     for (int i = 0; i < 2; ++i) { int R, C; stage_rc(tid * 16 + i * 8192, R, C); const int Rb = Epi::PERM ? ((R & ~31) + perm32(R & 31)) : R;
-        voffA[i] = (unsigned)(R * K + C) * 2u; voffB[i] = (unsigned)(Rb * K + C) * 2u; }
+        voffA[i] = (unsigned)(R * LD + C) * 2u; voffB[i] = (unsigned)(Rb * LD + C) * 2u; }
     const size_t kstep = (size_t)(BK * 2);
-    const size_t hstep = (size_t)HALF * K * 2;
+    const size_t hstep = (size_t)HALF * LD * 2;
     const size_t tstep = 2 * hstep;
     const unsigned ldsw = (unsigned)wid * 1024u;
     const int aoff = lds_byte(wr * 64 + fr, fq * 8), boff = lds_byte(wc * 32 + fr, fq * 8);
@@ -527,11 +528,12 @@
 }
 namespace scan {
 using namespace mk;
-template <int NROWS> __device__ __forceinline__ int img_off(int row, int c) { return (((c >> 5) * (NROWS / 16) + (row >> 4)) << 10) + ((row & 15) << 6) + ((c & 31) << 1); }
-__device__ __forceinline__ int tlane(int lane) { return ((lane >> 4) & 1) * 32 + (lane & 3) * 8 + (4 * (lane >> 5) + ((lane & 15) >> 2)) * 64; }
+template <int NROWS> __device__ __forceinline__ int img_off(int row, int c) { return (((c >> 5) * (NROWS / 16) + (row >> 4)) << 10) + ((row & 15) << 6) + (((((c & 31) >> 3) ^ ((row >> 2) & 3))) << 4) + ((c & 7) << 1); }
+__device__ __forceinline__ int tlane(int lane) { const int hh = lane >> 5, q = (lane & 15) >> 2, ch = 2 * ((lane >> 4) & 1) + ((lane & 3) >> 1), rowb = (4 * hh + q) * 64 + (lane & 1) * 8;
+  const int lo = rowb + ((ch ^ hh) << 4), hi = 512 + rowb + ((ch ^ (hh + 2)) << 4); return lo | (hi << 16); }
 __device__ __forceinline__ bf16x8 rfrag(LAS const char* p) { return *(LAS const bf16x8*)p; }
 __device__ __forceinline__ s16x4 tr4(LAS const char* p) { return __builtin_bit_cast(s16x4, __builtin_amdgcn_ds_read_tr16_b64_v4i16((LAS s16x4*)p)); }
-__device__ __forceinline__ bf16x8 tfrag(LAS const char* p) { const s16x4 lo = tr4(p), hi = tr4(p + 512); return (bf16x8){lo[0], lo[1], lo[2], lo[3], hi[0], hi[1], hi[2], hi[3]}; }
+__device__ __forceinline__ bf16x8 tfrag(LAS const char* base, int tl) { const s16x4 lo = tr4(base + (tl & 0xffff)), hi = tr4(base + (tl >> 16)); return (bf16x8){lo[0], lo[1], lo[2], lo[3], hi[0], hi[1], hi[2], hi[3]}; }
 __device__ __forceinline__ bf16x8 pack8(const f32x16& s, int b) {
   u32x4 w; w.x = cvtpk(s[b], s[b + 1]); w.y = cvtpk(s[b + 2], s[b + 3]); w.z = cvtpk(s[b + 4], s[b + 5]); w.w = cvtpk(s[b + 6], s[b + 7]); return __builtin_bit_cast(bf16x8, w);
 }
@@ -541,7 +543,7 @@
 __device__ __forceinline__ void chunk_core(LAS const char* Qm, LAS const char* Km, LAS const char* Vm, LAS const char* Ss, LAS const float* rowexp, LAS const float* colexp, LAS const float* isc,
                                            f32x16& res0, f32x16& res1, int wid, int lane) {
   constexpr int KS = DK / 16, NVT = DV / 32;
-  const int tb = wid & 3, vp = wid >> 2, r32 = lane & 31, hh = lane >> 5, tl = tlane(lane);
+  const int vp = wid >> 2, tb = vp ? 3 - (wid & 3) : (wid & 3), r32 = lane & 31, hh = lane >> 5, tl = tlane(lane);
   constexpr bool HOLDQ = (KS <= 4);
   bf16x8 qf[HOLDQ ? KS : 1];
   if (HOLDQ) {
@@ -558,8 +560,8 @@
 #pragma unroll
     for (int r = 0; r < 16; ++r) { const int sl = crow(r, hh); float w = __builtin_amdgcn_exp2f(re + colexp[32 * st + sl]); if (st == tb && sl > r32) w = 0.f; s[r] *= w; }
     const bf16x8 pa0 = pack8(s, 0), pa1 = pack8(s, 8);
-    { const bf16x8 v0 = tfrag(Vm + ((vp * 8 + 2 * st) << 10) + tl), v1 = tfrag(Vm + ((vp * 8 + 2 * st + 1) << 10) + tl); o0 = MFMA32(pa0, v0, o0); o0 = MFMA32(pa1, v1, o0); }
-    if (NVT > 2 && vp == 0) { const bf16x8 v0 = tfrag(Vm + ((2 * 8 + 2 * st) << 10) + tl), v1 = tfrag(Vm + ((2 * 8 + 2 * st + 1) << 10) + tl); o1 = MFMA32(pa0, v0, o1); o1 = MFMA32(pa1, v1, o1); }
+    { const bf16x8 v0 = tfrag(Vm + ((vp * 8 + 2 * st) << 10), tl), v1 = tfrag(Vm + ((vp * 8 + 2 * st + 1) << 10), tl); o0 = MFMA32(pa0, v0, o0); o0 = MFMA32(pa1, v1, o0); }
+    if (NVT > 2 && vp == 0) { const bf16x8 v0 = tfrag(Vm + ((2 * 8 + 2 * st) << 10), tl), v1 = tfrag(Vm + ((2 * 8 + 2 * st + 1) << 10), tl); o1 = MFMA32(pa0, v0, o1); o1 = MFMA32(pa1, v1, o1); }
   }
   f32x16 i0 = {}, i1 = {};
 #pragma unroll
@@ -580,7 +582,7 @@
 #pragma unroll
     for (int r = 0; r < 16; ++r) st_acc[r] *= sd;
 #pragma unroll
-    for (int ks = 0; ks < 8; ++ks) { const bf16x8 af = tfrag(Vw + ((vt * 8 + ks) << 10) + tl), bfr = tfrag(Km + ((dt_ * 8 + ks) << 10) + tl); st_acc = MFMA32(af, bfr, st_acc); }
+    for (int ks = 0; ks < 8; ++ks) { const bf16x8 af = tfrag(Vw + ((vt * 8 + ks) << 10), tl), bfr = tfrag(Km + ((dt_ * 8 + ks) << 10), tl); st_acc = MFMA32(af, bfr, st_acc); }
 #pragma unroll
     for (int r = 0; r < 16; ++r) *(LAS bf16*)(Ss + img_off<DV>(32 * vt + crow(r, hh), 32 * dt_ + r32)) = f2bf(st_acc[r]);
   }
@@ -603,7 +605,7 @@
 
 #define SCAN_BAR_L() do { asm volatile("s_waitcnt lgkmcnt(0)" ::: "memory"); __builtin_amdgcn_s_barrier(); asm volatile("" ::: "memory"); } while (0)
 
-__device__ __forceinline__ void mamba_chain(LAS char* lds, const bf16* __restrict__ UC, const float* __restrict__ G, const float* __restrict__ a_log, bf16* __restrict__ YD, int b, int h, int dir) {
+__device__ __forceinline__ void mamba_chain(LAS char* lds, const bf16* __restrict__ UC, const float* __restrict__ G, const float* __restrict__ a_log, bf16* __restrict__ YD, int b, int h, int dir, int pm = 15) {
   int tid_ = threadIdx.x; asm volatile("" : "+v"(tid_));
   const int tid = tid_, lane = tid & 63, wid = __builtin_amdgcn_readfirstlane(tid >> 6), g = h >> 1;
   LAS char* Qm = lds; LAS char* Km = lds + 32768; LAS char* Vm = lds + 65536; LAS char* Vw = lds + 81920; LAS char* Ss = lds + 98304;
@@ -612,18 +614,20 @@
   f32x16 st_acc = {};
   const float a = -__expf(a_log[dir * 4 + h]);
   const size_t rowb = (size_t)b * RB;
-  u32x4 pc[10]; float dtn[2] = {0.f, 0.f};
-#define MAMBA_LOAD(cc_) do { int row0_, seg0_, seglen_; chunk_rows((cc_), dir, row0_, seg0_, seglen_); int tq_ = tid; asm volatile("" : "+v"(tq_)); \
-    _Pragma("unroll") for (int k = 0; k < 10; ++k) { const int task = tq_ + 512 * k, io = task / 40, cg = task % 40; \
-      const int ucol = cg < 8 ? h * 64 + cg * 8 : (cg < 24 ? 256 + g * 128 + (cg - 8) * 8 : 512 + g * 128 + (cg - 24) * 8); \
-      pc[k] = *(const u32x4*)(UC + (rowb + row0_ + io) * 768 + ucol); } \
+  u32x4 pb[4], pcq[4], px[2]; float dtn[2] = {0.f, 0.f};
+  const int rB = tid >> 4, cB = tid & 15, rX = tid >> 3, cX = tid & 7;
+  const int iB = dir ? 127 - rB : rB, iX = dir ? 127 - rX : rX; const int oB = img_off<128>(iB, cB * 8), oX = img_off<128>(iX, cX * 8); const int stB = dir ? -2048 : 2048, stX = dir ? -4096 : 4096;
+#define MAMBA_LOAD(cc_) do { int row0_, seg0_, seglen_; chunk_rows((cc_), dir, row0_, seg0_, seglen_); \
+    const bf16* ub_ = UC + (rowb + row0_ + rB) * 768 + 256 + g * 128 + cB * 8; const bf16* ux_ = UC + (rowb + row0_ + rX) * 768 + h * 64 + cX * 8; \
+    _Pragma("unroll") for (int k = 0; k < 4; ++k) { pb[k] = *(const u32x4*)(ub_ + (size_t)k * 32 * 768); pcq[k] = *(const u32x4*)(ub_ + (size_t)k * 32 * 768 + 256); } \
+    _Pragma("unroll") for (int k = 0; k < 2; ++k) px[k] = *(const u32x4*)(ux_ + (size_t)k * 64 * 768); \
     if (wid == 0) { _Pragma("unroll") for (int e = 0; e < 2; ++e) { const int i = 2 * lane + e, io = dir ? 127 - i : i; dtn[e] = G[(rowb + row0_ + io) * 32 + 16 + dir * 4 + h]; } } } while (0)
   MAMBA_LOAD(0);
   SCAN_BAR();
 #pragma unroll 1
   for (int cc = 0; cc < 34; ++cc) {
     int row0, seg0, seglen; chunk_rows(cc, dir, row0, seg0, seglen);
-    if (wid == 0) {
+    if (wid == 0 && (pm & 1)) {
       float cum2[2];
       const float p0 = dtn[0] * a, p1 = p0 + dtn[1] * a; const float inc = wscan_add(p1, lane); const float exc = inc - p1;
       cum2[0] = exc + p0; cum2[1] = exc + p1; const float cend = __shfl(inc, 63);
@@ -632,26 +636,24 @@
       if (lane == 0) misc[0] = __builtin_amdgcn_exp2f(cend * L2E);
     }
     SCAN_BAR_L();
-    int tw_ = tid; asm volatile("" : "+v"(tw_));
-#pragma unroll
-    for (int k = 0; k < 10; ++k) {
-      const int task = tw_ + 512 * k, io = task / 40, cg = task % 40, i = dir ? 127 - io : io;
-      if (cg < 8) { const float s = vw[i]; u32x4 pw;
-#pragma unroll
-        for (int e = 0; e < 4; ++e) pw[e] = cvtpk(bf_lo(pc[k][e]) * s, bf_hi(pc[k][e]) * s);
-        *(LAS u32x4*)(Vm + img_off<128>(i, cg * 8)) = pc[k]; *(LAS u32x4*)(Vw + img_off<128>(i, cg * 8)) = pw; }
-      else if (cg < 24) *(LAS u32x4*)(Km + img_off<128>(i, (cg - 8) * 8)) = pc[k];
-      else *(LAS u32x4*)(Qm + img_off<128>(i, (cg - 24) * 8)) = pc[k];
+    if (pm & 2) {
+#pragma unroll
+      for (int k = 0; k < 4; ++k) { *(LAS u32x4*)(Km + oB + k * stB) = pb[k]; *(LAS u32x4*)(Qm + oB + k * stB) = pcq[k]; }
+#pragma unroll
+      for (int k = 0; k < 2; ++k) { const int i = dir ? iX - 64 * k : iX + 64 * k; const float sv = vw[i]; u32x4 pw;
+#pragma unroll
+        for (int e = 0; e < 4; ++e) pw[e] = cvtpk(bf_lo(px[k][e]) * sv, bf_hi(px[k][e]) * sv);
+        *(LAS u32x4*)(Vm + oX + k * stX) = px[k]; *(LAS u32x4*)(Vw + oX + k * stX) = pw; }
     }
     SCAN_BAR_L();
-    if (cc + 1 < 34) MAMBA_LOAD(cc + 1);
-    f32x16 res0, res1; chunk_core<128, 64>(Qm, Km, Vm, Ss, rowexp, colexp, isc, res0, res1, wid, lane);
-    { const int tb = wid & 3, vp = wid >> 2, r32 = lane & 31, hh = lane >> 5;
+    if (cc + 1 < 34 && (pm & 2)) MAMBA_LOAD(cc + 1);
+    f32x16 res0 = {}, res1 = {}; if (pm & 4) chunk_core<128, 64>(Qm, Km, Vm, Ss, rowexp, colexp, isc, res0, res1, wid, lane);
+    if (pm == 15) { const int vp = wid >> 2, tb = vp ? 3 - (wid & 3) : (wid & 3), r32 = lane & 31, hh = lane >> 5;
 #pragma unroll
       for (int r = 0; r < 16; ++r) { const int t = 32 * tb + crow(r, hh), io = dir ? 127 - t : t; YD[((size_t)dir * M + rowb + row0 + io) * 256 + h * 64 + 32 * vp + r32] = f2bf(res0[r]); } }
     const float sd = misc[0];
     SCAN_BAR_L();
-    state_update<128, 64>(Km, Vw, Ss, st_acc, sd, wid, lane);
+    if (pm & 8) state_update<128, 64>(Km, Vw, Ss, st_acc, sd, wid, lane);
   }
 #undef MAMBA_LOAD
   SCAN_BAR();
@@ -706,7 +708,7 @@
     SCAN_BAR_L();
     if (cc + 1 < 34) MLSTM_LOAD(cc + 1);
     f32x16 res0, res1; chunk_core<64, 96>(Qm, Km, Vm, Ss, rowexp, colexp, isc, res0, res1, wid, lane);
-    const int tb = wid & 3, vp = wid >> 2, r32 = lane & 31, hh = lane >> 5;
+    const int vp = wid >> 2, tb = vp ? 3 - (wid & 3) : (wid & 3), r32 = lane & 31, hh = lane >> 5;
     if (vp == 0 && r32 == 0) {
 #pragma unroll
       for (int r = 0; r < 16; ++r) den[32 * tb + crow(r, hh)] = res1[r];
@@ -768,12 +770,10 @@
 };
 struct EpiResid {
     static constexpr bool PERM = false, AFTER_DRAIN = false;
-    const float* xin_lat; const float* xin_ctx; float* xout_lat; float* xout_ctx; const float* mod; int gate_off; float gsign;
+    const float* xin_lat; float* xout_lat; const float* mod; int gate_off; float gsign;
     __device__ __forceinline__ void operator()(const f32x4 (&acc)[2][2][4][2], const Unit& u, int wr, int wc, int fr, int fq) const {
         const int b = u.pm / 17, tp = u.pm % 17;
-        const float* xin; float* xout; const float* gate;
-        if (tp == 0) { xin = xin_ctx + (size_t)b * 256 * 1024; xout = xout_ctx + (size_t)b * 256 * 1024; gate = mod + 8 * 6144 + gate_off; }
-        else { const size_t o = ((size_t)b * 4096 + (size_t)(tp - 1) * 256) * 1024; xin = xin_lat + o; xout = xout_lat + o; gate = mod + b * 6144 + gate_off; }
+        const size_t o = ((size_t)b * 4096 + (size_t)(tp - 1) * 256) * 1024; const float* xin = xin_lat + o; float* xout = xout_lat + o; const float* gate = mod + b * 6144 + gate_off;
         const int col0 = u.pn * BM + wc * 32 + 4 * fq;
 #pragma unroll
         for (int bj = 0; bj < 2; ++bj)
@@ -785,6 +785,26 @@
                     for (int m = 0; m < 4; ++m) { const size_t off = (size_t)(ai * HALF + wr * 64 + m * 16 + fr) * 1024 + cc; const f32x4 bs = *(const f32x4*)(xin + off); *(f32x4*)(xout + off) = bs + gv * acc[ai][bj][m][n]; }
                 asm volatile("" ::: "memory"); }
     }
+};
+struct EpiSlab {
+    static constexpr bool PERM = false, AFTER_DRAIN = false;
+    float* slab;
+    __device__ __forceinline__ void operator()(const f32x4 (&acc)[2][2][4][2], const Unit& u, int wr, int wc, int fr, int fq) const {
+#pragma unroll
+        for (int ai = 0; ai < 2; ++ai)
+#pragma unroll
+            for (int m = 0; m < 4; ++m) { float* rp = slab + (size_t)(ai * HALF + wr * 64 + m * 16 + fr) * 256 + wc * 32 + 4 * fq;
+#pragma unroll
+                for (int bj = 0; bj < 2; ++bj)
+#pragma unroll
+                    for (int n = 0; n < 2; ++n) *(f32x4*)(rp + bj * HALF + n * 16) = acc[ai][bj][m][n]; }
+    }
+};
+struct OneUnit {
+    Unit u;
+    __device__ __forceinline__ bool next(int i, Unit& o) const { if (i != 0) return false; o = u; return true; }
+    __device__ __forceinline__ void a_ready(const Unit&) const {}
+    __device__ __forceinline__ void done(const Unit&) const {}
 };
 struct LatentOrder {
     StaticOrder base;
@@ -820,10 +840,19 @@
 }
 __device__ __forceinline__ int win_srccol(int n) { return n < 2048 ? n : (n < 3072 ? n + 16 : (n < 3088 ? n - 1024 : (n < 3096 ? n : -1))); }
 
-__device__ __forceinline__ void norm_row(const float* xrow, const float* g, const float* shv, const float* scv, bf16* orow, int lane) {
+__device__ __forceinline__ void norm_row(const float* xrow, const float* g, const float* shv, const float* scv, bf16* orow, int lane, const float* slab = nullptr, const float* gate = nullptr, float* xout = nullptr) {
   const f32x4* xr = (const f32x4*)xrow + lane; f32x4 v[4]; float s = 0.f;
 #pragma unroll
-  for (int j = 0; j < 4; ++j) { v[j] = xr[64 * j]; s += (v[j].x * v[j].x + v[j].y * v[j].y) + (v[j].z * v[j].z + v[j].w * v[j].w); }
+  for (int j = 0; j < 4; ++j) v[j] = xr[64 * j];
+  if (slab) {
+#pragma unroll
+    for (int j = 0; j < 4; ++j) { f32x4 a = {0.f, 0.f, 0.f, 0.f};
+#pragma unroll
+      for (int ks = 0; ks < 8; ++ks) a += *(const f32x4*)(slab + (size_t)(j * 8 + ks) * 65536 + 4 * lane);
+      v[j] += ((const f32x4*)gate)[64 * j + lane] * a; if (xout) ((f32x4*)xout)[64 * j + lane] = v[j]; }
+  }
+#pragma unroll
+  for (int j = 0; j < 4; ++j) s += (v[j].x * v[j].x + v[j].y * v[j].y) + (v[j].z * v[j].z + v[j].w * v[j].w);
   const float rs = rsqrtf(wave_sum(s) * (1.f / DM) + EPS);
   unsigned long long* o8 = (unsigned long long*)orow + lane;
 #pragma unroll
@@ -854,7 +883,6 @@
   LAS unsigned char* lds = (LAS unsigned char*)lds_raw;
   volatile LAS unsigned* MISC = (volatile LAS unsigned*)(lds + MISC_OFF);
   const int tid0 = threadIdx.x, wave = __builtin_amdgcn_readfirstlane(tid0 >> 6);
-  const int G = gridDim.x; const int bx = blockIdx.x; const int vcu = (G % 8 == 0) ? (bx % 8) * (G / 8) + bx / 8 : bx;
   for (int u = tid0; u < (LDS_BYTES - LDSCTL_OFF) / 4; u += NWAVES * 64) ((LAS unsigned*)(lds + LDSCTL_OFF))[u] = 0u;
   __syncthreads();
   if (tid0 < 25) ((volatile LAS unsigned long long*)(lds + MISC_OFF + 256))[tid0] = (unsigned long long)(uintptr_t)args.in[tid0];
@@ -866,37 +894,60 @@
 #ifndef MK_PROBE_NOCHAIN
 #define MK_PROBE_NOCHAIN 0
 #endif
+#ifndef MK_PROBE_PM
+#define MK_PROBE_PM 15
+#endif
+#ifndef MK_PROBE_NOATTN
+#define MK_PROBE_NOATTN 0
+#endif
+#ifndef MK_PROBE_NOMAMBA
+#define MK_PROBE_NOMAMBA 0
+#endif
+#ifndef MK_PROBE_NOMLSTM
+#define MK_PROBE_NOMLSTM 0
+#endif
 #define AIN(k) ((const float*)(GAS const float*)(uintptr_t)(((unsigned long long)(unsigned)__builtin_amdgcn_readfirstlane((int)MISC[64 + 2 * (k) + 1]) << 32) | (unsigned long long)(unsigned)__builtin_amdgcn_readfirstlane((int)MISC[64 + 2 * (k)])))
-#define PH_PROLOG int tid = threadIdx.x; asm volatile("" : "+v"(tid)); const int lane = tid & 63; (void)lane; GAS unsigned char* wsg_ = (GAS unsigned char*)args.ws; asm volatile("" : "+s"(wsg_)); unsigned char* wsp = (unsigned char*)wsg_;
-  const int gw = vcu * NWAVES + wave, NGW = G * NWAVES;
+#define PH_PROLOG int tid = threadIdx.x; asm volatile("" : "+v"(tid)); const int lane = tid & 63; (void)lane; int bx_ = blockIdx.x, G_ = gridDim.x; if (kind != 0) asm volatile("" : "+s"(bx_), "+s"(G_)); const int bx = bx_, G = G_, vcu = (G % 8 == 0) ? (bx % 8) * (G / 8) + bx / 8 : bx, gw = vcu * NWAVES + wave, NGW = G * NWAVES; (void)gw; (void)NGW; (void)vcu; GAS unsigned char* wsg_ = (GAS unsigned char*)args.ws; asm volatile("" : "+s"(wsg_)); unsigned char* wsp = (unsigned char*)wsg_;
 
   const int nph = 1 + 9 * args.n_layers + 1;
 #pragma unroll 1
   for (int ph = args.ph_lo; ph < args.ph_hi; ++ph) {
   int kind, l = 0;
   if (ph == 0) kind = 0; else if (ph == nph - 1) kind = 10; else { l = (ph - 1) / 9; kind = 1 + (ph - 1) % 9; }
-  if (kind == 0) { PH_PROLOG if ((MK_PHSEL >> 0) & 1) for (int rp = 0; rp < args.rep[0]; ++rp) {
+  const int nrep = args.rep[kind];
+  if (kind == 0) { PH_PROLOG if ((MK_PHSEL >> 0) & 1) for (int rp = 0; rp < nrep; ++rp) {
     {
-      if (vcu >= G - 24) {
+      if (vcu < 192) {
         LAS float* sc = (LAS float*)(lds + RING_OFF);
+        LAS float* red = (LAS float*)(lds + RING_OFF + 36864);
         for (int i = tid; i < 9 * DM; i += NWAVES * 64) { const int j = i / DM, k = i % DM; const float v = j < 8 ? AIN(I_C)[j * DM + k] : AIN(I_CCTX)[k]; sc[i] = v / (1.f + __expf(-v)); }
         __syncthreads();
-        const int o = (vcu - (G - 24)) * 512 + tid;
-        const int l = o / 6144, n = o % 6144; const float* w = AIN(I_WADA) + (size_t)l * DM * 6144 + n;
+        const int col = vcu * 64 + lane, l = col / 6144, n = col % 6144; const float* w = AIN(I_WADA) + (size_t)l * DM * 6144 + n + (size_t)(wave * 128) * 6144;
         float acc[9];
 #pragma unroll
         for (int j = 0; j < 9; ++j) acc[j] = 0.f;
-        for (int k = 0; k < DM; ++k) { const float wv = w[(size_t)k * 6144];
-#pragma unroll
-          for (int j = 0; j < 9; ++j) acc[j] += sc[j * DM + k] * wv; }
-        const float bb = AIN(I_BADA)[l * 6144 + n];
-#pragma unroll
-        for (int j = 0; j < 9; ++j) ((float*)(wsp + WS_MOD))[(size_t)(l * 9 + j) * 6144 + n] = acc[j] + bb;
+#pragma unroll 1
+        for (int k0 = 0; k0 < 128; k0 += 8) { float wv[8];
+#pragma unroll
+          for (int u = 0; u < 8; ++u) wv[u] = w[(size_t)(k0 + u) * 6144];
+#pragma unroll
+          for (int u = 0; u < 8; ++u)
+#pragma unroll
+            for (int j = 0; j < 9; ++j) acc[j] += sc[j * DM + wave * 128 + k0 + u] * wv[u]; }
+#pragma unroll
+        for (int j = 0; j < 9; ++j) red[(wave * 9 + j) * 64 + lane] = acc[j];
+        __syncthreads();
+        if (wave == 0) { const float bb = AIN(I_BADA)[l * 6144 + n];
+#pragma unroll
+          for (int j = 0; j < 9; ++j) { float sum = bb;
+#pragma unroll
+            for (int wv_ = 0; wv_ < 8; ++wv_) sum += red[(wv_ * 9 + j) * 64 + lane];
+            ((float*)(wsp + WS_MOD))[(size_t)(l * 9 + j) * 6144 + n] = sum; } }
         __syncthreads();
       }
       for (int i = gw * 64 + lane; i < T * 32; i += NGW * 64) { const int t = i >> 5, e = i & 31, fi = e & 15; const float invf = __builtin_amdgcn_exp2f(-(float)fi * (13.287712379549449f / 16.f));
         const float ang = (float)(e < 16 ? (t >> 6) : (t & 63)) * invf; ((float*)(wsp + WS_CS))[i] = __cosf(ang); ((float*)(wsp + WS_CS))[T * 32 + i] = __sinf(ang); }
-      LAS float* scr = (LAS float*)(lds + RING_OFF + 40960 + wave * 8704);
+      LAS float* scr = (LAS float*)(lds + RING_OFF + 57344 + wave * 8704);
       constexpr int I_IN = 16 * 104, I_OUT = 16 * 32, I_1 = 16 * 128, I_2 = 64 * 32, I_L = I_IN + I_OUT + I_1 + I_2;
       for (int it = gw; it < 2 * I_L; it += NGW) {
         const int l = it / I_L; int r = it % I_L; unsigned char* wl = (wsp) + WS_W + (size_t)l * W_LAYER;
@@ -909,16 +960,17 @@
   } }
 
   {
-    if (kind == 1) { PH_PROLOG if ((MK_PHSEL >> 1) & 1) for (int rp = 0; rp < args.rep[1]; ++rp) {
+    if (kind == 1) { PH_PROLOG if ((MK_PHSEL >> 1) & 1) for (int rp = 0; rp < nrep; ++rp) {
       for (int m = gw; m < M; m += NGW) { const int b = m / RB, r = m % RB; const bool isc = r < NC;
         const float* xr = isc ? (l == 0 ? AIN(I_CTX) : (const float*)(wsp + WS_XC)) + ctx_off(b, r) : (l == 0 ? AIN(I_X) : (const float*)args.out) + lat_off(b, r - NC); const float* mr = (((float*)(wsp + WS_MOD)) + (size_t)l * 9 * 6144) + (isc ? 8 : b) * 6144;
-        norm_row(xr, AIN(I_GN1) + l * DM, mr, mr + 1024, ((bf16*)(wsp + WS_H)) + (size_t)m * DM, lane); }
+        const bool sl = isc && l == 1;
+        norm_row(xr, AIN(I_GN1) + l * DM, mr, mr + 1024, ((bf16*)(wsp + WS_H)) + (size_t)m * DM, lane, sl ? ((const float*)(wsp + WS_SLAB)) + (size_t)(b * 32) * 65536 + (size_t)r * 256 : nullptr, ((const float*)(wsp + WS_MOD)) + 8 * 6144 + 5120, nullptr); }
     } }
-    if (kind == 2) { PH_PROLOG if ((MK_PHSEL >> 2) & 1) for (int rp = 0; rp < args.rep[2]; ++rp) {
-      { pg8::Gemm g{((bf16*)(wsp + WS_H)), (const bf16*)((wsp + WS_W + (size_t)l * W_LAYER) + WO_IN), M, NP, DM}; pg8::StaticOrder S; S.init(M, NP, G, bx);
+    if (kind == 2) { PH_PROLOG if ((MK_PHSEL >> 2) & 1) for (int rp = 0; rp < nrep; ++rp) {
+      { pg8::Gemm g{((bf16*)(wsp + WS_H)), (const bf16*)((wsp + WS_W + (size_t)l * W_LAYER) + WO_IN), M, NP, DM, DM}; pg8::StaticOrder S; S.init(M, NP, G, bx);
         pg8::EpiInProj E{((bf16*)(wsp + WS_P)), ((float*)(wsp + WS_G))}; pg8::gemm_phase<pg8::EpiInProj, pg8::StaticOrder, true, true>(lds + RING_OFF, g, S, E); }
     } }
-    if (kind == 3) { PH_PROLOG if ((MK_PHSEL >> 3) & 1) for (int rp = 0; rp < args.rep[3]; ++rp) {
+    if (kind == 3) { PH_PROLOG if ((MK_PHSEL >> 3) & 1) for (int rp = 0; rp < nrep; ++rp) {
       { const float* gq = AIN(I_GQ) + l * 64; const float* gk = AIN(I_GK) + l * 64; const float* cw = AIN(I_CW) + l * 3 * 768; const float* cb = AIN(I_CB) + l * 768;
         bf16* Pq = ((bf16*)(wsp + WS_P)); bf16* UCb = ((bf16*)(wsp + WS_UC)); float* Gp = ((float*)(wsp + WS_G)); const float* cst = ((const float*)(wsp + WS_CS));
         const int hw = 2 * gw + (lane >> 5), l32 = lane & 31, which = hw % 3, j = l32 & 7, slot = 4 * which + (l32 >> 3);
@@ -962,15 +1014,16 @@
             *gp = o; }
         } }
     } }
-    if (kind == 4) { PH_PROLOG if ((MK_PHSEL >> 4) & 1) for (int rp = 0; rp < args.rep[4]; ++rp) {
+    if (kind == 4) { PH_PROLOG if ((MK_PHSEL >> 4) & 1) for (int rp = 0; rp < nrep; ++rp) {
       {
 #ifndef MK_NO_MAMBA
-        if (bx < 64 && (rp == 0 || !MK_PROBE_NOCHAIN)) scan::mamba_chain((LAS char*)lds, ((bf16*)(wsp + WS_UC)), ((float*)(wsp + WS_G)), AIN(I_ALOG) + l * 8, ((bf16*)(wsp + WS_YD)), bx >> 3, (bx >> 1) & 3, bx & 1);
+        if (bx < 64 && (rp == 0 || !(MK_PROBE_NOCHAIN || MK_PROBE_NOMAMBA))) scan::mamba_chain((LAS char*)lds, ((bf16*)(wsp + WS_UC)), ((float*)(wsp + WS_G)), AIN(I_ALOG) + l * 8, ((bf16*)(wsp + WS_YD)), bx >> 3, (bx >> 1) & 3, bx & 1, rp == 0 ? 15 : MK_PROBE_PM);
 #endif
 #ifndef MK_NO_MLSTM
-        if (bx >= 64 && bx < 128 && (rp == 0 || !MK_PROBE_NOCHAIN)) { const int c = bx - 64; scan::mlstm_chain((LAS char*)lds, ((bf16*)(wsp + WS_P)), ((float*)(wsp + WS_G)), ((bf16*)(wsp + WS_HC)), c >> 3, (c >> 1) & 3, c & 1); }
+        if (bx >= 64 && bx < 128 && (rp == 0 || !(MK_PROBE_NOCHAIN || MK_PROBE_NOMLSTM))) { const int c = bx - 64; scan::mlstm_chain((LAS char*)lds, ((bf16*)(wsp + WS_P)), ((float*)(wsp + WS_G)), ((bf16*)(wsp + WS_HC)), c >> 3, (c >> 1) & 3, c & 1); }
 #endif
         const int nunits = (l == 1) ? 1024 : 1088;
+        if (rp == 0 || !MK_PROBE_NOATTN)
         for (;;) {
           if (tid == 0) MISC[16] = __hip_atomic_fetch_add(((unsigned*)(wsp + WS_CTL)) + CW_QUEUE + 64 * (l * 4 + rp), 1u, RLX_AGENT);
           __syncthreads(); const int idx = __builtin_amdgcn_readfirstlane((int)MISC[16]); __syncthreads();
@@ -978,7 +1031,7 @@
           attn_item(idx, ((bf16*)(wsp + WS_P)), ((bf16*)(wsp + WS_Y)), AIN(I_SINK) + l * 4, (char*)lds_raw + RING_OFF);
         } }
     } }
-    if (kind == 5) { PH_PROLOG if ((MK_PHSEL >> 5) & 1) for (int rp = 0; rp < args.rep[5]; ++rp) {
+    if (kind == 5) { PH_PROLOG if ((MK_PHSEL >> 5) & 1) for (int rp = 0; rp < nrep; ++rp) {
       { const float* gml = AIN(I_GML) + l * 256; const float* gss = AIN(I_GSSM) + l * 256; const float* dsk = AIN(I_DSK) + l * 4;
         for (int m = gw; m < M; m += NGW) { const int r = m % RB; if ((l == 1) && r < NC) continue;
           const int c0 = 4 * lane;
@@ -1002,28 +1055,33 @@
             *(u32x2*)(((bf16*)(wsp + WS_Y)) + (size_t)m * DM + 768 + c0) = (u32x2){cvtpk(v[0] * rs * gg[0], v[1] * rs * gg[1]), cvtpk(v[2] * rs * gg[2], v[3] * rs * gg[3])}; }
         } }
     } }
-    if (kind == 6) { PH_PROLOG if ((MK_PHSEL >> 6) & 1) for (int rp = 0; rp < args.rep[6]; ++rp) {
-      { pg8::Gemm g{((bf16*)(wsp + WS_Y)), (const bf16*)((wsp + WS_W + (size_t)l * W_LAYER) + WO_OUT), M, DM, DM}; pg8::EpiResid E{(l == 0 ? AIN(I_X) : (const float*)args.out), (l == 0 ? AIN(I_CTX) : (const float*)(wsp + WS_XC)), (args.out), ((float*)(wsp + WS_XC)), (((float*)(wsp + WS_MOD)) + (size_t)l * 9 * 6144), 2048, (rp & 1) ? -1.f : 1.f};
-        if (!(l == 1)) { pg8::StaticOrder S; S.init(M, DM, G, bx); pg8::gemm_phase<pg8::EpiResid, pg8::StaticOrder, true, true>(lds + RING_OFF, g, S, E); }
-        else { pg8::LatentOrder S; S.init(DM, G, bx); pg8::gemm_phase<pg8::EpiResid, pg8::LatentOrder, true, true>(lds + RING_OFF, g, S, E); } }
+    if (kind == 6) { PH_PROLOG if ((MK_PHSEL >> 6) & 1) for (int rp = 0; rp < nrep; ++rp) {
+      { pg8::Gemm g{((bf16*)(wsp + WS_Y)), (const bf16*)((wsp + WS_W + (size_t)l * W_LAYER) + WO_OUT), M, DM, DM, DM}; pg8::EpiResid E{(l == 0 ? AIN(I_X) : (const float*)args.out), (args.out), (((float*)(wsp + WS_MOD)) + (size_t)l * 9 * 6144), 2048, (rp & 1) ? -1.f : 1.f};
+        { pg8::LatentOrder S; S.init(DM, G, bx); pg8::gemm_phase<pg8::EpiResid, pg8::LatentOrder, true, true>(lds + RING_OFF, g, S, E); }
+        if (l == 0) for (int sid = bx; sid < 256; sid += G) {
+          const int un = sid >> 3, ks = sid & 7; pg8::Gemm gs{g.A + 128 * ks, g.Bt + 128 * ks, M, DM, 128, DM}; pg8::OneUnit S1{{(un >> 2) * 17, un & 3}}; pg8::EpiSlab ES{((float*)(wsp + WS_SLAB)) + (size_t)sid * 65536};
+          pg8::gemm_phase<pg8::EpiSlab, pg8::OneUnit, true, true>(lds + RING_OFF, gs, S1, ES); } }
     } }
-    if (kind == 7) { PH_PROLOG if ((MK_PHSEL >> 7) & 1) for (int rp = 0; rp < args.rep[7]; ++rp) {
+    if (kind == 7) { PH_PROLOG if ((MK_PHSEL >> 7) & 1) for (int rp = 0; rp < nrep; ++rp) {
       for (int m = gw; m < M; m += NGW) { const int b = m / RB, r = m % RB; const bool isc = r < NC; if ((l == 1) && isc) continue;
         const float* xr = isc ? ((float*)(wsp + WS_XC)) + ctx_off(b, r) : (args.out) + lat_off(b, r - NC); const float* mr = (((float*)(wsp + WS_MOD)) + (size_t)l * 9 * 6144) + (isc ? 8 : b) * 6144;
-        norm_row(xr, AIN(I_GN2) + l * DM, mr + 3072, mr + 4096, ((bf16*)(wsp + WS_H)) + (size_t)m * DM, lane); }
+        const bool sl = isc && l == 0;
+        norm_row(sl ? AIN(I_CTX) + ctx_off(b, r) : xr, AIN(I_GN2) + l * DM, mr + 3072, mr + 4096, ((bf16*)(wsp + WS_H)) + (size_t)m * DM, lane, sl ? ((const float*)(wsp + WS_SLAB)) + (size_t)(b * 32) * 65536 + (size_t)r * 256 : nullptr, mr + 2048, sl ? ((float*)(wsp + WS_XC)) + ctx_off(b, r) : nullptr); }
     } }
-    if (kind == 8) { PH_PROLOG if ((MK_PHSEL >> 8) & 1) for (int rp = 0; rp < args.rep[8]; ++rp) {
-      { pg8::Gemm g{((bf16*)(wsp + WS_H)), (const bf16*)((wsp + WS_W + (size_t)l * W_LAYER) + WO_1), M, DFF, DM}; pg8::EpiRelu2 E{((bf16*)(wsp + WS_U))};
+    if (kind == 8) { PH_PROLOG if ((MK_PHSEL >> 8) & 1) for (int rp = 0; rp < nrep; ++rp) {
+      { pg8::Gemm g{((bf16*)(wsp + WS_H)), (const bf16*)((wsp + WS_W + (size_t)l * W_LAYER) + WO_1), M, DFF, DM, DM}; pg8::EpiRelu2 E{((bf16*)(wsp + WS_U))};
         if (!(l == 1)) { pg8::StaticOrder S; S.init(M, DFF, G, bx); pg8::gemm_phase<pg8::EpiRelu2, pg8::StaticOrder, true, true>(lds + RING_OFF, g, S, E); }
         else { pg8::LatentOrder S; S.init(DFF, G, bx); pg8::gemm_phase<pg8::EpiRelu2, pg8::LatentOrder, true, true>(lds + RING_OFF, g, S, E); } }
     } }
-    if (kind == 9) { PH_PROLOG if ((MK_PHSEL >> 9) & 1) for (int rp = 0; rp < args.rep[9]; ++rp) {
-      { pg8::Gemm g{((bf16*)(wsp + WS_U)), (const bf16*)((wsp + WS_W + (size_t)l * W_LAYER) + WO_2), M, DM, DFF}; pg8::EpiResid E{(args.out), ((float*)(wsp + WS_XC)), (args.out), ((float*)(wsp + WS_XC)), (((float*)(wsp + WS_MOD)) + (size_t)l * 9 * 6144), 5120, (rp & 1) ? -1.f : 1.f};
-        if (!(l == 1)) { pg8::StaticOrder S; S.init(M, DM, G, bx); pg8::gemm_phase<pg8::EpiResid, pg8::StaticOrder, true, true>(lds + RING_OFF, g, S, E); }
-        else { pg8::LatentOrder S; S.init(DM, G, bx); pg8::gemm_phase<pg8::EpiResid, pg8::LatentOrder, true, true>(lds + RING_OFF, g, S, E); } }
+    if (kind == 9) { PH_PROLOG if ((MK_PHSEL >> 9) & 1) for (int rp = 0; rp < nrep; ++rp) {
+      { pg8::Gemm g{((bf16*)(wsp + WS_U)), (const bf16*)((wsp + WS_W + (size_t)l * W_LAYER) + WO_2), M, DM, DFF, DFF}; pg8::EpiResid E{(args.out), (args.out), (((float*)(wsp + WS_MOD)) + (size_t)l * 9 * 6144), 5120, (rp & 1) ? -1.f : 1.f};
+        { pg8::LatentOrder S; S.init(DM, G, bx); pg8::gemm_phase<pg8::EpiResid, pg8::LatentOrder, true, true>(lds + RING_OFF, g, S, E); }
+        if (l == 0) for (int sid = bx; sid < 256; sid += G) {
+          const int un = sid >> 3, ks = sid & 7; pg8::Gemm gs{g.A + 512 * ks, g.Bt + 512 * ks, M, DM, 512, DFF}; pg8::OneUnit S1{{(un >> 2) * 17, un & 3}}; pg8::EpiSlab ES{((float*)(wsp + WS_SLAB)) + (size_t)sid * 65536};
+          pg8::gemm_phase<pg8::EpiSlab, pg8::OneUnit, true, true>(lds + RING_OFF, gs, S1, ES); } }
     } }
   }
-  if (kind == 10) { PH_PROLOG if ((MK_PHSEL >> 10) & 1) for (int rp = 0; rp < args.rep[10]; ++rp) {
+  if (kind == 10) { PH_PROLOG if ((MK_PHSEL >> 10) & 1) for (int rp = 0; rp < nrep; ++rp) {
     { const float* gf = AIN(I_GFIN);
       for (int m = gw; m < NB * T; m += NGW) { f32x4* xr = (f32x4*)((args.out) + (size_t)m * DM) + lane; f32x4 v[4]; float s = 0.f;
 #pragma unroll
```

New measurement: 3.152 ms. -7.4%, faster.
